# Optimization experiments

Hardware: AMD Instinct MI355X
Metric: run time of the kernel (lower is better)

Reference implementation:

```python
"""One inference step of a hybrid streaming encoder trunk (DEPTH post-norm DeepNorm layers).

Trunk: h = LN_in(x). Each layer runs two parallel head groups on the same h, using one
combined input projection and one output projection:
  mixer A: sliding-window (128, rounded out to whole 64-frame chunks) grouped-query attention
           with rotary positions and learned per-head attention sinks, in banded chunk blocks;
  mixer B: RWKV-7 time mixing (token shift, data-dependent decay, vector-valued delta-rule state).
  h = LN1(ALPHA * h + W_out [A(h) ; B(h)])
  h = LN2(ALPHA * h + W_down(gelu(g) * u)),  [g ; u] = causal_dwconv3(h W_up)
Inputs:
  x_prompt (BATCH, SEQ, D_MODEL)            first SEQ frames of new streams, positions 0..SEQ-1
  x_sample (DEC_BATCH, DEC_SEQ, D_MODEL)    next frames, positions PAST_LEN..PAST_LEN+DEC_SEQ-1
  cache_k, cache_v (DEPTH, DEC_BATCH, WINDOW, ATT_KV_HEADS, HEAD_DIM)  rotated keys / values of the newest WINDOW frames
  state_wkv (DEPTH, DEC_BATCH, RW_HEADS, HEAD_DIM, HEAD_DIM)            RWKV-7 state (value x key)
  state_shift (DEPTH, DEC_BATCH, 1, RW_COLS)                            last projected RWKV row (token shift)
  state_ffn_conv (DEPTH, DEC_BATCH, CONV_W - 1, 2 * D_FF)               last up-projected rows of the channel mixer
  then all weights.
Output tuple:
  (y_prompt (BATCH, SEQ, D_MODEL), y_sample (DEC_BATCH, DEC_SEQ, D_MODEL),
   p_k, p_v (DEPTH, BATCH, WINDOW, ATT_KV_HEADS, HEAD_DIM), p_wkv (DEPTH, BATCH, RW_HEADS, HEAD_DIM, HEAD_DIM),
   p_shift (DEPTH, BATCH, 1, RW_COLS), p_conv (DEPTH, BATCH, CONV_W - 1, 2 * D_FF),
   s_k, s_v, s_wkv, s_shift, s_conv: same layouts with DEC_BATCH)
"""
import jax, jax.numpy as jnp
from jax import lax

D_MODEL = 2048
BATCH = 4
SEQ = 2048
DEPTH = 1
DEC_BATCH = 8
DEC_SEQ = 32
PAST_LEN = 1024

CHUNK = 64
HEAD_DIM = 64
ATT_HEADS = D_MODEL // 2 // HEAD_DIM
ATT_KV_HEADS = 2
ATT_GROUP = ATT_HEADS // ATT_KV_HEADS
ATT_WIDTH = ATT_HEADS * HEAD_DIM
KV_WIDTH = ATT_KV_HEADS * HEAD_DIM
WINDOW = 128
WINDOW_CHUNKS = WINDOW // CHUNK
ROPE_THETA = 10000.0
ATT_SCALE = HEAD_DIM ** -0.5
RW_HEADS = D_MODEL // 2 // HEAD_DIM
RW_WIDTH = RW_HEADS * HEAD_DIM
DECAY_LORA = 64
AAA_LORA = 64
GATE_LORA = 160
LNX_EPS = 64e-5
ATT_SIZES = (ATT_WIDTH, KV_WIDTH, KV_WIDTH)
RW_SIZES = (RW_WIDTH, DECAY_LORA, RW_WIDTH, RW_WIDTH, AAA_LORA, GATE_LORA)
ATT_COLS = ATT_WIDTH + 2 * KV_WIDTH
RW_COLS = 3 * RW_WIDTH + DECAY_LORA + AAA_LORA + GATE_LORA
IN_COLS = ATT_COLS + RW_COLS
MIX_WIDTH = ATT_WIDTH + RW_WIDTH
D_FF = 5632
CONV_W = 3
LN_EPS = 1e-5
ALPHA = (2 * DEPTH) ** 0.25
BETA = (8 * DEPTH) ** -0.25


def layer_norm(x, g, b, eps=LN_EPS):
    xf = x.astype(jnp.float32)
    mu = jnp.mean(xf, -1, keepdims=True)
    var = jnp.mean(jnp.square(xf - mu), -1, keepdims=True)
    return ((xf - mu) * lax.rsqrt(var + eps) * g + b).astype(x.dtype)


def split_cols(p, sizes):
    out, start = [], 0
    for s in sizes:
        out.append(p[..., start:start + s])
        start += s
    return out


def rope(x, pos):
    half = HEAD_DIM // 2
    inv = ROPE_THETA ** (-jnp.arange(half, dtype=jnp.float32) / half)
    ang = pos.astype(jnp.float32)[:, None] * inv[None, :]
    cos = jnp.cos(ang)[None, :, None, :]
    sin = jnp.sin(ang)[None, :, None, :]
    xf = x.astype(jnp.float32)
    x1, x2 = xf[..., :half], xf[..., half:]
    return jnp.concatenate([x1 * cos - x2 * sin, x2 * cos + x1 * sin], -1).astype(x.dtype)


def sink_softmax(s, sink):
    m = jnp.maximum(jnp.max(s, -1), sink)
    p = jnp.exp(s - m[..., None])
    den = jnp.sum(p, -1) + jnp.exp(sink - m)
    return p / den[..., None]


def band_attention_prompt(q, k, v, sinks):
    B, T = q.shape[0], q.shape[1]
    nc = T // CHUNK
    qc = q.reshape(B, nc, CHUNK, ATT_KV_HEADS, ATT_GROUP, HEAD_DIM)

    def band(t):
        tc = t.reshape(B, nc, CHUNK, ATT_KV_HEADS, HEAD_DIM)
        tp = jnp.pad(tc, ((0, 0), (WINDOW_CHUNKS, 0), (0, 0), (0, 0), (0, 0)))
        return jnp.concatenate([tp[:, i:i + nc] for i in range(WINDOW_CHUNKS + 1)], axis=2)

    kb, vb = band(k), band(v)
    slot_chunk = jnp.repeat(jnp.arange(WINDOW_CHUNKS + 1), CHUNK)
    valid = (jnp.arange(nc)[:, None] - WINDOW_CHUNKS + slot_chunk[None, :]) >= 0
    s = jnp.einsum('bnqkgd,bnskd->bnkgqs', qc, kb, preferred_element_type=jnp.float32) * ATT_SCALE
    s = jnp.where(valid[None, :, None, None, None, :], s, -jnp.inf)
    p = sink_softmax(s, sinks.astype(jnp.float32).reshape(ATT_KV_HEADS, ATT_GROUP, 1))
    o = jnp.einsum('bnkgqs,bnskd->bnqkgd', p.astype(v.dtype), vb)
    return o.reshape(B, T, ATT_WIDTH)


def window_attention_step(q, k_new, v_new, k_buf, v_buf, sinks):
    B, T = q.shape[0], q.shape[1]
    k_all = jnp.concatenate([k_buf, k_new], axis=1)
    v_all = jnp.concatenate([v_buf, v_new], axis=1)
    qg = q.reshape(B, T, ATT_KV_HEADS, ATT_GROUP, HEAD_DIM)
    s = jnp.einsum('bqkgd,bskd->bkgqs', qg, k_all, preferred_element_type=jnp.float32) * ATT_SCALE
    p = sink_softmax(s, sinks.astype(jnp.float32).reshape(ATT_KV_HEADS, ATT_GROUP, 1))
    o = jnp.einsum('bkgqs,bskd->bqkgd', p.astype(v_all.dtype), v_all)
    return o.reshape(B, T, ATT_WIDTH), k_all[:, -WINDOW:], v_all[:, -WINDOW:]


def wkv7_scan(r, decay, k, v, a, b, s0):
    def step(S, inp):
        r_t, w_t, k_t, v_t, a_t, b_t = inp
        sa = jnp.einsum('bhij,bhj->bhi', S, a_t)
        S = S * w_t[:, :, None, :] + sa[..., None] * b_t[:, :, None, :] + v_t[..., None] * k_t[:, :, None, :]
        return S, jnp.einsum('bhij,bhj->bhi', S, r_t)

    xs = tuple(jnp.moveaxis(t, 1, 0) for t in (r, decay, k, v, a, b))
    s_last, out = lax.scan(step, s0, xs)
    return jnp.moveaxis(out, 0, 1), s_last


def token_mixer(x, pos, shift_prev, wkv0, k_buf, v_buf, lp):
    B, T = x.shape[0], x.shape[1]
    p = x @ lp['w_in']
    p_att, p_rw = p[..., :ATT_COLS], p[..., ATT_COLS:]
    q, k, v = split_cols(p_att, ATT_SIZES)
    q = rope(q.reshape(B, T, ATT_HEADS, HEAD_DIM), pos)
    k = rope(k.reshape(B, T, ATT_KV_HEADS, HEAD_DIM), pos)
    v = v.reshape(B, T, ATT_KV_HEADS, HEAD_DIM)
    if k_buf is None:
        att = band_attention_prompt(q, k, v, lp['sinks'])
        k_win, v_win = k[:, -WINDOW:], v[:, -WINDOW:]
    else:
        att, k_win, v_win = window_attention_step(q, k, v, k_buf, v_buf, lp['sinks'])
    prev = jnp.concatenate([shift_prev, p_rw[:, :-1]], axis=1)
    xs = p_rw + (prev - p_rw) * lp['mu']
    r, wd, kr, vr, ad, gd = split_cols(xs, RW_SIZES)
    w_log = -jax.nn.softplus(-(lp['w0'] + jnp.tanh(wd) @ lp['w2'])) - 0.5
    decay = jnp.exp(-jnp.exp(w_log.astype(jnp.float32)))
    a = jax.nn.sigmoid(lp['a0'] + ad @ lp['a2'])
    g = jax.nn.sigmoid(gd) @ lp['g2']

    def heads(t):
        return t.reshape(B, T, RW_HEADS, HEAD_DIM).astype(jnp.float32)

    kk = heads(kr * lp['k_k'])
    kk = kk / jnp.maximum(jnp.sqrt(jnp.sum(kk * kk, -1, keepdims=True)), 1e-12)
    kr = kr * (1.0 + (a - 1.0) * lp['k_a'])
    rh, kh, vh, ah = heads(r), heads(kr), heads(vr), heads(a)
    o, wkv_last = wkv7_scan(rh, heads(decay), kh, vh, -kk, kk * ah, wkv0.astype(jnp.float32))
    mo = jnp.mean(o, -1, keepdims=True)
    vo = jnp.mean(jnp.square(o - mo), -1, keepdims=True)
    on = ((o - mo) * lax.rsqrt(vo + LNX_EPS)).reshape(B, T, RW_WIDTH) * lp['lnx_g'] + lp['lnx_b']
    bonus = jnp.sum(rh * kh * lp['r_k'].astype(jnp.float32), -1, keepdims=True) * vh
    rw_out = ((on + bonus.reshape(B, T, RW_WIDTH)) * g).astype(x.dtype)
    mixed = jnp.concatenate([att.astype(x.dtype), rw_out], axis=-1) @ lp['w_out']
    return mixed, k_win, v_win, wkv_last.astype(wkv0.dtype), p_rw[:, -1:]


def conv_ffn(x, conv_prev, lp):
    T = x.shape[1]
    up = x @ lp['w_up']
    ext = jnp.concatenate([conv_prev, up], axis=1)
    c = lp['conv_b']
    for i in range(CONV_W):
        c = c + ext[:, i:i + T] * lp['conv_w'][i]
    gate, val = c[..., :D_FF], c[..., D_FF:]
    y = (jax.nn.gelu(gate, approximate=False) * val) @ lp['w_down']
    return y, ext[:, -(CONV_W - 1):]


def setup_inputs(seed: int = 0) -> dict:
    key = jax.random.key(seed)
    ks = jax.random.split(key, 32)
    f32 = jnp.float32
    nrm = lambda k, shape, s=1.0: (jax.random.normal(k, shape, f32) * s)
    return {
        'x_prompt': nrm(ks[0], (BATCH, SEQ, D_MODEL)),
        'x_sample': nrm(ks[1], (DEC_BATCH, DEC_SEQ, D_MODEL)),
        'cache_k': nrm(ks[2], (DEPTH, DEC_BATCH, WINDOW, ATT_KV_HEADS, HEAD_DIM)),
        'cache_v': nrm(ks[3], (DEPTH, DEC_BATCH, WINDOW, ATT_KV_HEADS, HEAD_DIM)),
        'state_wkv': nrm(ks[4], (DEPTH, DEC_BATCH, RW_HEADS, HEAD_DIM, HEAD_DIM), 0.5),
        'state_shift': nrm(ks[5], (DEPTH, DEC_BATCH, 1, RW_COLS)),
        'state_ffn_conv': nrm(ks[6], (DEPTH, DEC_BATCH, CONV_W - 1, 2 * D_FF)),
        'ln_in_g': 1.0 + nrm(ks[7], (D_MODEL,), 0.02),
        'ln_in_b': nrm(ks[8], (D_MODEL,), 0.02),
        'w_in': nrm(ks[9], (DEPTH, D_MODEL, IN_COLS), D_MODEL ** -0.5),
        'attn_sinks': nrm(ks[10], (DEPTH, ATT_HEADS)),
        'rw_mu': jax.random.uniform(ks[11], (DEPTH, RW_COLS), f32),
        'rw_w0': jax.random.uniform(ks[12], (DEPTH, RW_WIDTH), f32, -6.0, -1.0),
        'rw_w2': nrm(ks[13], (DEPTH, DECAY_LORA, RW_WIDTH), 0.1 * DECAY_LORA ** -0.5),
        'rw_a0': nrm(ks[14], (DEPTH, RW_WIDTH), 0.1),
        'rw_a2': nrm(ks[15], (DEPTH, AAA_LORA, RW_WIDTH), 0.1 * AAA_LORA ** -0.5),
        'rw_g2': nrm(ks[16], (DEPTH, GATE_LORA, RW_WIDTH), GATE_LORA ** -0.5),
        'rw_k_k': 0.85 + nrm(ks[17], (DEPTH, RW_WIDTH), 0.02),
        'rw_k_a': 1.0 + nrm(ks[18], (DEPTH, RW_WIDTH), 0.02),
        'rw_r_k': nrm(ks[19], (DEPTH, RW_HEADS, HEAD_DIM), 0.1),
        'rw_lnx_g': 1.0 + nrm(ks[20], (DEPTH, RW_WIDTH), 0.02),
        'rw_lnx_b': nrm(ks[21], (DEPTH, RW_WIDTH), 0.02),
        'w_out': nrm(ks[22], (DEPTH, MIX_WIDTH, D_MODEL), BETA * MIX_WIDTH ** -0.5),
        'ln1_g': 1.0 + nrm(ks[23], (DEPTH, D_MODEL), 0.02),
        'ln1_b': nrm(ks[24], (DEPTH, D_MODEL), 0.02),
        'ffn_w_up': nrm(ks[25], (DEPTH, D_MODEL, 2 * D_FF), D_MODEL ** -0.5),
        'ffn_conv_w': nrm(ks[26], (DEPTH, CONV_W, 2 * D_FF), CONV_W ** -0.5),
        'ffn_conv_b': nrm(ks[27], (DEPTH, 2 * D_FF), 0.02),
        'ffn_w_down': nrm(ks[28], (DEPTH, D_FF, D_MODEL), BETA * D_FF ** -0.5),
        'ln2_g': 1.0 + nrm(ks[29], (DEPTH, D_MODEL), 0.02),
        'ln2_b': nrm(ks[30], (DEPTH, D_MODEL), 0.02),
    }


def reference(x_prompt, x_sample, cache_k, cache_v, state_wkv, state_shift, state_ffn_conv,
              ln_in_g, ln_in_b, w_in, attn_sinks, rw_mu, rw_w0, rw_w2, rw_a0, rw_a2, rw_g2,
              rw_k_k, rw_k_a, rw_r_k, rw_lnx_g, rw_lnx_b, w_out, ln1_g, ln1_b,
              ffn_w_up, ffn_conv_w, ffn_conv_b, ffn_w_down, ln2_g, ln2_b):
    def layer_params(l):
        return {'w_in': w_in[l], 'sinks': attn_sinks[l], 'mu': rw_mu[l], 'w0': rw_w0[l], 'w2': rw_w2[l],
                'a0': rw_a0[l], 'a2': rw_a2[l], 'g2': rw_g2[l], 'k_k': rw_k_k[l], 'k_a': rw_k_a[l],
                'r_k': rw_r_k[l], 'lnx_g': rw_lnx_g[l], 'lnx_b': rw_lnx_b[l], 'w_out': w_out[l],
                'w_up': ffn_w_up[l], 'conv_w': ffn_conv_w[l], 'conv_b': ffn_conv_b[l], 'w_down': ffn_w_down[l]}

    def run(x, pos, layer_states):
        h = layer_norm(x, ln_in_g, ln_in_b)
        ks_, vs_, ws_, ss_, cs_ = [], [], [], [], []
        for l in range(DEPTH):
            ck, cv, cw, csh, cf = layer_states[l]
            lp = layer_params(l)
            m, kb, vb, wkv, sh = token_mixer(h, pos, csh, cw, ck, cv, lp)
            h = layer_norm(ALPHA * h + m, ln1_g[l], ln1_b[l])
            f, cb = conv_ffn(h, cf, lp)
            h = layer_norm(ALPHA * h + f, ln2_g[l], ln2_b[l])
            ks_.append(kb); vs_.append(vb); ws_.append(wkv); ss_.append(sh); cs_.append(cb)
        return h, jnp.stack(ks_), jnp.stack(vs_), jnp.stack(ws_), jnp.stack(ss_), jnp.stack(cs_)

    bp, tp = x_prompt.shape[0], x_prompt.shape[1]
    prompt_states = [(None, None,
                      jnp.zeros((bp, RW_HEADS, HEAD_DIM, HEAD_DIM), jnp.float32),
                      jnp.zeros((bp, 1, RW_COLS), x_prompt.dtype),
                      jnp.zeros((bp, CONV_W - 1, 2 * D_FF), x_prompt.dtype)) for _ in range(DEPTH)]
    y_prompt, p_k, p_v, p_wkv, p_shift, p_conv = run(x_prompt, jnp.arange(tp, dtype=jnp.int32), prompt_states)

    ts = x_sample.shape[1]
    sample_states = [(cache_k[l], cache_v[l], state_wkv[l], state_shift[l], state_ffn_conv[l]) for l in range(DEPTH)]
    y_sample, s_k, s_v, s_wkv, s_shift, s_conv = run(
        x_sample, PAST_LEN + jnp.arange(ts, dtype=jnp.int32), sample_states)
    return (y_prompt, y_sample, p_k, p_v, p_wkv, p_shift, p_conv, s_k, s_v, s_wkv, s_shift, s_conv)
```

## Files before the change

kernel.hip:

```cpp
#include <hip/hip_runtime.h>
#include <cstdio>
#include <cstdint>

#ifndef DUP_K
#define DUP_K -1
#endif
#ifndef DUP_MASK
#define DUP_MASK 0u
#endif
#define REP(k) for (int rep_ = 0; rep_ < ((DUP_K == (k) || ((DUP_MASK >> (k)) & 1u)) ? 2 : 1); ++rep_)
#ifndef MK_PER_PHASE
#define MK_PER_PHASE 0
#endif

namespace pg8 {
#define PG8_LAS __attribute__((address_space(3)))
typedef unsigned short bf16_t;
typedef short bf16x8 __attribute__((ext_vector_type(8)));
typedef float f32x4 __attribute__((ext_vector_type(4)));
typedef unsigned u32x4 __attribute__((ext_vector_type(4)));
constexpr int BM = 256, BK = 64, HALF = 128, HTB = HALF * BK * 2, STAGE_BYTES = 8 * HTB, NXCD = 8, WGM = 8;

__host__ __device__ __forceinline__ int lds_byte(int r, int c) { const int st = (r >> 4) * 2 + (c >> 5), rr = r & 15, cc = c & 31, ob = rr * 64 + cc * 2; return st * 1024 + (ob ^ (((ob >> 9) & 1) << 5)); }
__host__ __device__ __forceinline__ void stage_rc(int b, int& R, int& C) { const int st = b / 1024, sb = b % 1024, swz = sb ^ (((sb >> 9) & 1) << 5); R = (st >> 1) * 16 + swz / 64; C = (st & 1) * 32 + (swz % 64) / 2; }
__host__ __device__ __forceinline__ int perm32(int rho) { const int n = rho >> 4, i = rho & 15; return 8 * (i >> 2) + 4 * n + (i & 3); }

struct Unit { int pm, pn, kt0, nt, ks; };
struct Gemm { const bf16_t* A; const bf16_t* Bt; int M, N, K, lda, ldb; };

struct StaticOrder {
    int nM, nN, nwg, G, c, ntf;
    __host__ __device__ void init(int M, int N, int G_, int c_, int K_ = 2048) { nM = M / BM; nN = N / BM; nwg = nM * nN; G = G_; c = c_; ntf = K_ / BK; }
    __host__ __device__ bool next(int i, Unit& u) const {
        u.kt0 = 0; u.nt = ntf; u.ks = 0;
        const long L = (long)i * G + c; if (L >= nwg) return false;
        int wgid = (int)L; { const int q = nwg / NXCD, r = nwg % NXCD, xcd = wgid % NXCD, off = wgid / NXCD; wgid = (xcd < r ? xcd * (q + 1) : r * (q + 1) + (xcd - r) * q) + off; }
        const int nig = WGM * nN, gid = wgid / nig, fm = gid * WGM, gsz = (nM - fm) < WGM ? (nM - fm) : WGM;
        u.pm = fm + ((wgid % nig) % gsz); u.pn = (wgid % nig) / gsz; return true;
    }
};

struct SubOrder {
    int pm, nN, S, ntp, G, c;
    __host__ __device__ void init(int pm_, int N, int K, int S_, int G_, int c_) { pm = pm_; nN = N / BM; S = S_; ntp = K / BK / S_; G = G_; c = c_; }
    __host__ __device__ bool next(int i, Unit& u) const {
        const long j = (long)i * G + c; if (j >= nN * S) return false;
        u.pm = pm; u.pn = (int)j % nN; u.ks = (int)j / nN; u.kt0 = u.ks * ntp; u.nt = ntp; return true;
    }
};
__device__ __forceinline__ unsigned cvt_pk_bf16(float lo, float hi) { unsigned r; asm volatile("v_cvt_pk_bf16_f32 %0, %1, %2" : "=v"(r) : "v"(lo), "v"(hi)); return r; }
typedef float f32x2 __attribute__((ext_vector_type(2)));
__device__ __forceinline__ f32x2 gelu_pk(f32x2 v) {
    const f32x2 av = __builtin_elementwise_abs(v), d = av * 0.2316418882f + 1.0f;
    f32x2 t; t.x = __builtin_amdgcn_rcpf(d.x); t.y = __builtin_amdgcn_rcpf(d.y);
    f32x2 q = t * 0.5307027145f + (-0.7265760135f); q = q * t + 0.7107068705f; q = q * t + (-0.142248368f); q = q * t + 0.127414796f; q = q * t;
    const f32x2 s = (v * v) * (-0.72134752044f);
    f32x2 e; e.x = __builtin_amdgcn_exp2f(s.x); e.y = __builtin_amdgcn_exp2f(s.y);
    const f32x2 m = v * (q * e), r = v - m;
    f32x2 o; o.x = v.x < 0.f ? m.x : r.x; o.y = v.y < 0.f ? m.y : r.y; return o;
}

template <class Epi, class Sched, bool ALIGN_EPI = false, bool SP2 = false>
__device__ __forceinline__ void gemm_phase(PG8_LAS unsigned char* lds, const Gemm g, const Sched& S, const Epi& E) {
    int tid_ = threadIdx.x; asm volatile("" : "+v"(tid_));
    const int tid = tid_, wid = __builtin_amdgcn_readfirstlane(tid >> 6), lane = tid & 63, wr = wid >> 2, wc = wid & 3, fr = lane & 15, fq = lane >> 4;
    unsigned voffA[2], voffB[2];
#pragma unroll
    for (int i = 0; i < 2; ++i) { int R, C; stage_rc(tid * 16 + i * 8192, R, C); const int Rb = Epi::PERM ? ((R & ~31) + perm32(R & 31)) : R;
        voffA[i] = (unsigned)(R * g.lda + C) * 2u; voffB[i] = (unsigned)(Rb * g.ldb + C) * 2u; }
    const size_t kstep = (size_t)(BK * 2);
    const size_t hstepA = (size_t)HALF * g.lda * 2, hstepB = (size_t)HALF * g.ldb * 2;
    const size_t tstepA = 2 * hstepA, tstepB = 2 * hstepB;
    const unsigned ldsw = (unsigned)wid * 1024u;
    const int aoff = lds_byte(wr * 64 + fr, fq * 8), boff = lds_byte(wc * 32 + fr, fq * 8);
#define PG8_SA(b, h) (((b) * 2 + (h)) * HTB)
#define PG8_SB(b, h) ((4 + (b) * 2 + (h)) * HTB)
#define PG8_STAGE(bufoff, gbase, voff) do { _Pragma("unroll") for (int _i = 0; _i < 2; ++_i) \
        __builtin_amdgcn_global_load_lds((const unsigned*)((const char*)(gbase) + (voff)[_i]), (PG8_LAS unsigned*)(lds + (bufoff) + ldsw + _i * 8192), 16, 0, 0); } while (0)
#define PG8_LDA(dst, b, h) do { _Pragma("unroll") for (int m = 0; m < 4; ++m) _Pragma("unroll") for (int k = 0; k < 2; ++k) dst[m][k] = *(const PG8_LAS bf16x8*)(lds + PG8_SA(b, h) + aoff + m * 2048 + k * 1024); } while (0)
#define PG8_LDB(dst, b, h) do { _Pragma("unroll") for (int n = 0; n < 2; ++n) _Pragma("unroll") for (int k = 0; k < 2; ++k) dst[n][k] = *(const PG8_LAS bf16x8*)(lds + PG8_SB(b, h) + boff + n * 2048 + k * 1024); } while (0)
#define PG8_MMA(ai, bj, At, Bt) do { __builtin_amdgcn_s_setprio(1); _Pragma("unroll") for (int m = 0; m < 4; ++m) _Pragma("unroll") for (int n = 0; n < 2; ++n) _Pragma("unroll") for (int k = 0; k < 2; ++k) \
        acc[ai][bj][m][n] = __builtin_amdgcn_mfma_f32_16x16x32_bf16(Bt[n][k], At[m][k], acc[ai][bj][m][n], 0, 0, 0); __builtin_amdgcn_s_setprio(0); } while (0)
#define PG8_WAIT_V(n) asm volatile("s_waitcnt vmcnt(" #n ")" ::: "memory")
#define PG8_WAIT_L(n) asm volatile("s_waitcnt lgkmcnt(" #n ")" ::: "memory")
#define PG8_BAR __builtin_amdgcn_s_barrier()
#define PG8_SCHED __builtin_amdgcn_sched_barrier(0)
    Unit cur, nxt; int ui = 0;
    if (!S.next(0, cur)) return;
    f32x4 acc[2][2][4][2];
#pragma unroll
    for (int a = 0; a < 2; ++a)
#pragma unroll
        for (int b = 0; b < 2; ++b)
#pragma unroll
            for (int m = 0; m < 4; ++m)
#pragma unroll
                for (int n = 0; n < 2; ++n) acc[a][b][m][n] = (f32x4){0.f, 0.f, 0.f, 0.f};
    bf16x8 At[4][2], B0[2][2], B1[2][2];
    int nt = cur.nt;
    const char* cA = (const char*)g.A + (size_t)cur.pm * tstepA + (size_t)cur.kt0 * kstep; const char* cB = (const char*)g.Bt + (size_t)cur.pn * tstepB + (size_t)cur.kt0 * kstep;
    if constexpr (SP2) {
        PG8_STAGE(PG8_SB(0, 0), cB, voffB); PG8_STAGE(PG8_SB(0, 1), cB + hstepB, voffB); PG8_STAGE(PG8_SA(0, 0), cA, voffA); PG8_STAGE(PG8_SA(0, 1), cA + hstepA, voffA);
        if (wr == 1) PG8_BAR;
        PG8_WAIT_V(2); PG8_BAR;
        PG8_STAGE(PG8_SB(1, 0), cB + kstep, voffB); PG8_STAGE(PG8_SA(1, 0), cA + kstep, voffA); PG8_STAGE(PG8_SB(1, 1), cB + hstepB + kstep, voffB);
        PG8_WAIT_V(6); PG8_BAR;
    } else {
        PG8_STAGE(PG8_SB(0, 0), cB, voffB); PG8_STAGE(PG8_SA(0, 0), cA, voffA); PG8_STAGE(PG8_SB(0, 1), cB + hstepB, voffB); PG8_STAGE(PG8_SA(0, 1), cA + hstepA, voffA);
        if (wr == 1) PG8_BAR;
        PG8_WAIT_V(4); PG8_BAR;
        PG8_STAGE(PG8_SB(1, 0), cB + kstep, voffB); PG8_STAGE(PG8_SA(1, 0), cA + kstep, voffA); PG8_STAGE(PG8_SB(1, 1), cB + hstepB + kstep, voffB);
        PG8_WAIT_V(6); PG8_BAR;
    }
    for (;;) {
        const bool has_next = S.next(ui + 1, nxt);
        const char* nA = has_next ? (const char*)g.A + (size_t)nxt.pm * tstepA + (size_t)nxt.kt0 * kstep : cA; const char* nB = has_next ? (const char*)g.Bt + (size_t)nxt.pn * tstepB + (size_t)nxt.kt0 * kstep : cB;
        for (int t = 0; t < nt; t += 2) {
            const bool last = (t == nt - 2);
            const char* a1 = cA + (size_t)(t + 1) * kstep;
            const char* a2 = last ? nA : cA + (size_t)(t + 2) * kstep; const char* b2 = last ? nB : cB + (size_t)(t + 2) * kstep;
            const char* a3 = a2 + kstep; const char* b3 = b2 + kstep;
            if constexpr (SP2) {
            PG8_LDB(B0, 0, 0); PG8_LDB(B1, 0, 1); PG8_SCHED; PG8_LDA(At, 0, 0); PG8_STAGE(PG8_SA(1, 1), a1 + hstepA, voffA);
            PG8_WAIT_V(8); PG8_WAIT_L(0); PG8_BAR; PG8_MMA(0, 0, At, B0); PG8_MMA(0, 1, At, B1); PG8_BAR; PG8_SCHED;
            PG8_LDA(At, 0, 1); PG8_STAGE(PG8_SB(0, 0), b2, voffB); PG8_STAGE(PG8_SB(0, 1), b2 + hstepB, voffB); PG8_STAGE(PG8_SA(0, 0), a2, voffA);
            PG8_WAIT_V(8); PG8_WAIT_L(0); PG8_BAR; PG8_MMA(1, 0, At, B0); PG8_MMA(1, 1, At, B1); PG8_BAR; PG8_SCHED;
            PG8_LDB(B0, 1, 0); PG8_LDB(B1, 1, 1); PG8_SCHED; PG8_LDA(At, 1, 0); PG8_STAGE(PG8_SA(0, 1), a2 + hstepA, voffA);
            PG8_WAIT_V(8); PG8_WAIT_L(0); PG8_BAR; PG8_MMA(0, 0, At, B0); PG8_MMA(0, 1, At, B1); PG8_BAR; PG8_SCHED;
            PG8_LDA(At, 1, 1); PG8_STAGE(PG8_SB(1, 0), b3, voffB); PG8_STAGE(PG8_SB(1, 1), b3 + hstepB, voffB); PG8_STAGE(PG8_SA(1, 0), a3, voffA);
            PG8_WAIT_V(8); PG8_WAIT_L(0); PG8_BAR; PG8_MMA(1, 0, At, B0); PG8_MMA(1, 1, At, B1); PG8_BAR; PG8_SCHED;
            } else {
            PG8_LDB(B0, 0, 0); PG8_SCHED; PG8_LDA(At, 0, 0); PG8_STAGE(PG8_SA(1, 1), a1 + hstepA, voffA);
            PG8_WAIT_L(8); PG8_BAR; PG8_WAIT_L(0); PG8_MMA(0, 0, At, B0); PG8_BAR; PG8_SCHED;
            PG8_LDB(B1, 0, 1); PG8_STAGE(PG8_SB(0, 0), b2, voffB);
            PG8_BAR; PG8_WAIT_L(0); PG8_MMA(0, 1, At, B1); PG8_BAR;
            PG8_LDA(At, 0, 1); PG8_STAGE(PG8_SA(0, 0), a2, voffA);
            PG8_BAR; PG8_WAIT_L(0); PG8_MMA(1, 0, At, B0); PG8_BAR; PG8_SCHED;
            PG8_STAGE(PG8_SB(0, 1), b2 + hstepB, voffB);
            PG8_WAIT_V(6); PG8_BAR; PG8_MMA(1, 1, At, B1); PG8_BAR;
            PG8_LDB(B0, 1, 0); PG8_SCHED; PG8_LDA(At, 1, 0); PG8_STAGE(PG8_SA(0, 1), a2 + hstepA, voffA);
            PG8_WAIT_L(8); PG8_BAR; PG8_WAIT_L(0); PG8_MMA(0, 0, At, B0); PG8_BAR; PG8_SCHED;
            PG8_LDB(B1, 1, 1); PG8_STAGE(PG8_SB(1, 0), b3, voffB);
            PG8_BAR; PG8_WAIT_L(0); PG8_MMA(0, 1, At, B1); PG8_BAR;
            PG8_LDA(At, 1, 1); PG8_STAGE(PG8_SA(1, 0), a3, voffA);
            PG8_BAR; PG8_WAIT_L(0); PG8_MMA(1, 0, At, B0); PG8_BAR; PG8_SCHED;
            PG8_STAGE(PG8_SB(1, 1), b3 + hstepB, voffB);
            PG8_WAIT_V(6); PG8_BAR; PG8_MMA(1, 1, At, B1); PG8_BAR;
            }
        }
        if constexpr (ALIGN_EPI) { if (wr == 0) PG8_BAR; }
        E(acc, cur, wr, wc, fr, fq);
        if (!has_next) break;
#pragma unroll
        for (int a = 0; a < 2; ++a)
#pragma unroll
            for (int b = 0; b < 2; ++b)
#pragma unroll
                for (int m = 0; m < 4; ++m)
#pragma unroll
                    for (int n = 0; n < 2; ++n) acc[a][b][m][n] = (f32x4){0.f, 0.f, 0.f, 0.f};
        cur = nxt; cA = nA; cB = nB; nt = cur.nt; ++ui;
        if constexpr (ALIGN_EPI) { if (wr == 1) PG8_BAR; }
    }
    PG8_WAIT_V(0);
    if constexpr (!ALIGN_EPI) { if (wr == 0) PG8_BAR; }
    PG8_BAR;
#undef PG8_SA
#undef PG8_SB
#undef PG8_STAGE
#undef PG8_LDA
#undef PG8_LDB
#undef PG8_MMA
#undef PG8_WAIT_V
#undef PG8_WAIT_L
#undef PG8_BAR
#undef PG8_SCHED
}
}

constexpr int NWAVES = 8;
constexpr int DM = 2048, NTOK = 8448, NPROMPT = 8192;
constexpr int INC = 4640, N1 = 4864, RWC = 3360, PRW_LD = 3584, DFF = 5632, NUP = 11264;
constexpr float LN_EPS = 1e-5f, LNX_EPS = 64e-5f;
constexpr float ALPHA = 1.189207115002721f;
constexpr int RC_R = 0, RC_WD = 1024, RC_K = 1088, RC_V = 2112, RC_AD = 3136, RC_GD = 3200;
constexpr size_t O_Y = 0, O_PK = 17301504, O_PV = 17367040, O_PWKV = 17432576, O_PSHIFT = 17694720, O_PCONV = 17708160,
                 O_SK = 17798272, O_SV = 17929344, O_SWKV = 18060416, O_SSHIFT = 18584704, O_SCONV = 18611584;
constexpr size_t MiB = 1u << 20;
constexpr size_t QMiB = 1u << 18;
constexpr size_t WS_CTL = 0, CTL_ZERO_BYTES = 1 * MiB;
constexpr size_t WS_BT1 = 1 * MiB;
constexpr size_t WS_BT4 = 1 * MiB;
constexpr size_t WS_H0B = 23 * MiB;
constexpr size_t WS_REC = 23 * MiB;
constexpr size_t WS_G   = 188 * MiB;
constexpr size_t WS_SLAB = 23 * MiB;
constexpr size_t WS_UP  = 23 * MiB;
constexpr size_t WS_PRW = 818 * QMiB;
constexpr size_t WS_BT3 = 818 * QMiB;
constexpr size_t WS_O   = 994 * QMiB;
constexpr size_t WS_H1B = 994 * QMiB;
constexpr size_t WS_ALORA = 1049 * QMiB;
constexpr size_t WS_ASIG = 1082 * QMiB;
constexpr size_t WS_VCOPY = 287 * MiB;
constexpr size_t WS_ACT = 818 * QMiB;
constexpr size_t WS_BT2 = 1218 * QMiB;
constexpr size_t WS_MIX = 1250 * QMiB;
constexpr size_t WS_KB  = 1382 * QMiB;
constexpr size_t KB_SAMP = (size_t)NPROMPT * 128;
constexpr size_t WS_VT  = WS_KB + (KB_SAMP + 8 * 160 * 128) * 2;
constexpr size_t VT_SAMP = (size_t)4 * 128 * 2048;
constexpr size_t WS_ROPE = WS_VT + (VT_SAMP + 8 * 128 * 160) * 2;
constexpr size_t WS_RKR = WS_ROPE + 2048 * 64 * 4;
constexpr size_t WS_END = WS_RKR + (size_t)NTOK * 16 * 4;
constexpr size_t WS_BTD = 1214 * QMiB;
constexpr size_t WS_BTA = WS_BTD + 1024 * 128 * 2;
constexpr size_t WS_BTG = WS_BTA + 1024 * 128 * 2;
static_assert(WS_BTG + 1024 * 256 * 2 <= 1218 * QMiB, "lora weights below bt2");
static_assert(WS_END <= 352 * MiB, "ws map");
static_assert(WS_ALORA >= WS_PRW + (size_t)NTOK * PRW_LD * 2, "alora after prw");
static_assert(WS_ACT + (size_t)NTOK * DFF * 2 <= WS_BT2, "act below bt2");
static_assert(WS_VCOPY + (size_t)NTOK * 1024 * 2 <= WS_BTD, "vcopy below lora weights");
static_assert(WS_REC + (size_t)NTOK * 16 * 320 * 4 <= WS_G, "rec below g");
static_assert(WS_UP + (size_t)NTOK * NUP * 2 <= WS_BT3, "up below bt3");
constexpr int CW_BAR = 4096;

constexpr int RING_BYTES = 131072;
constexpr int LDSCTL_OFF = RING_BYTES, MISC_OFF = LDSCTL_OFF + 320;
constexpr int LDS_BYTES = 147456;

#define GAS __attribute__((address_space(1)))
#define LAS __attribute__((address_space(3)))
typedef unsigned short bf16;
typedef unsigned v4u __attribute__((ext_vector_type(4)));
typedef unsigned v2u __attribute__((ext_vector_type(2)));
typedef float f32x4 __attribute__((ext_vector_type(4)));
typedef float f32x2 __attribute__((ext_vector_type(2)));
typedef float f32x16 __attribute__((ext_vector_type(16)));
typedef short bf16x8 __attribute__((ext_vector_type(8)));
typedef short s16x4 __attribute__((ext_vector_type(4)));
typedef GAS unsigned gu32;
#define RLX_AGENT __ATOMIC_RELAXED, __HIP_MEMORY_SCOPE_AGENT
#define LDS_WAIT() asm volatile("s_waitcnt lgkmcnt(0)" ::: "memory")
#define VM_WAIT() asm volatile("s_waitcnt vmcnt(0)" ::: "memory")
__device__ __forceinline__ unsigned f2bf(float f) { unsigned u = __builtin_bit_cast(unsigned, f); return (u + 0x7fffu + ((u >> 16) & 1u)) >> 16; }
__device__ __forceinline__ unsigned pk2(float lo, float hi) { return f2bf(lo) | (f2bf(hi) << 16); }
__device__ __forceinline__ float bf_lo(unsigned w) { return __builtin_bit_cast(float, w << 16); }
__device__ __forceinline__ float bf_hi(unsigned w) { return __builtin_bit_cast(float, w & 0xffff0000u); }

#define XB_TMO      128
#define XB_XCNT(j)  (256  + 64 * (j))
#define XB_XSUB(j)  (1280 + 64 * (j))
#define XB_XGEN(j)  (2304 + 64 * (j))
#define XB_TOP      3328
#define XB_TOPGEN   3392
#define XCD_BAR_WORDS 3456
#define XB_SPIN_CAP (1u << 18)
__device__ __forceinline__ unsigned xb_ld(unsigned* p)              { return __hip_atomic_load(p, __ATOMIC_RELAXED, __HIP_MEMORY_SCOPE_AGENT); }
__device__ __forceinline__ unsigned xb_add(unsigned* p, unsigned v) { return __hip_atomic_fetch_add(p, v, __ATOMIC_RELAXED, __HIP_MEMORY_SCOPE_AGENT); }
__device__ __forceinline__ unsigned xb_xcc_id() { return (unsigned)__builtin_amdgcn_s_getreg((3 << 11) | 20) & 0xFu; }
#define XB_SPIN(cond, bar) do { unsigned _sp = 0; while (cond) { __builtin_amdgcn_s_sleep(1); \
    if ((++_sp & 255u) == 0u) { if (xb_ld(&(bar)[XB_TMO])) break; if (_sp > XB_SPIN_CAP) { atomicAdd(&(bar)[XB_TMO], 1u); break; } } } } while (0)
struct XcdBarrier { unsigned* bar; unsigned x; volatile LAS unsigned* st; };
__device__ __forceinline__ XcdBarrier xcd_barrier_post(unsigned* bar, volatile LAS unsigned* st) {
    XcdBarrier b; b.bar = bar; b.x = xb_xcc_id(); b.st = st;
    if (threadIdx.x == 0) (void)xb_add(&bar[XB_XCNT(b.x)], 1u);
    return b;
}
__device__ __forceinline__ void xcd_barrier_complete(unsigned* bar, unsigned x, unsigned& nloc, unsigned& nx) {
    const unsigned G = gridDim.x * gridDim.y * gridDim.z;
    unsigned sum, cnt, mine, sp = 0u;
    for (;;) {
        sum = 0u; cnt = 0u; mine = 0u;
#pragma unroll
        for (unsigned j = 0; j < 16; ++j) { const unsigned c = xb_ld(&bar[XB_XCNT(j)]); sum += c; cnt += (c > 0u) ? 1u : 0u; mine = (j == x) ? c : mine; }
        if (sum == G) break;
        __builtin_amdgcn_s_sleep(1);
        if ((++sp & 255u) == 0u) { if (xb_ld(&bar[XB_TMO])) break; if (sp > XB_SPIN_CAP) { atomicAdd(&bar[XB_TMO], 1u); break; } }
    }
    nloc = mine > 0u ? mine : 1u; nx = cnt > 0u ? cnt : 1u;
}
__device__ __forceinline__ void xcd_barrier(const XcdBarrier& b) {
    asm volatile("s_waitcnt vmcnt(0)" ::: "memory");
    __syncthreads();
    if (threadIdx.x == 0) {
        unsigned* bar = b.bar;
        __builtin_amdgcn_s_waitcnt(0);
        unsigned nloc = b.st[0], nx = b.st[1];
        if (nloc == 0u) { xcd_barrier_complete(bar, b.x, nloc, nx); b.st[0] = nloc; b.st[1] = nx; }
        const unsigned old = xb_add(&bar[XB_XSUB(b.x)], 1u);
        const unsigned gen = old / nloc;
        if (old + 1u == (gen + 1u) * nloc) {
            __builtin_amdgcn_fence(__ATOMIC_RELEASE, "agent");
            asm volatile("s_waitcnt vmcnt(0)" ::: "memory");
            const unsigned og = xb_add(&bar[XB_TOP], 1u);
            const unsigned tg = og / nx;
            if (og + 1u == (tg + 1u) * nx) xb_add(&bar[XB_TOPGEN], 1u);
            else XB_SPIN(xb_ld(&bar[XB_TOPGEN]) == tg, bar);
            __builtin_amdgcn_fence(__ATOMIC_ACQUIRE, "agent");
            xb_add(&bar[XB_XGEN(b.x)], 1u);
            asm volatile("s_waitcnt vmcnt(0)" ::: "memory");
        } else {
            XB_SPIN(xb_ld(&bar[XB_XGEN(b.x)]) == gen, bar);
            __builtin_amdgcn_fence(__ATOMIC_ACQUIRE, "agent");
            asm volatile("s_waitcnt vmcnt(0)" ::: "memory");
        }
    }
    __syncthreads();
}

struct RowInfo { int seq, t, L, pos; };
__device__ __forceinline__ RowInfo rowinfo(int m) {
    RowInfo r;
    if (m < NPROMPT) { r.seq = m >> 11; r.t = m & 2047; r.L = 2048; r.pos = r.t; }
    else { const int q = m - NPROMPT; r.seq = 4 + (q >> 5); r.t = q & 31; r.L = 32; r.pos = 1024 + r.t; }
    return r;
}
__device__ __forceinline__ float wave_sum(float v) {
#pragma unroll
    for (int o = 1; o < 64; o <<= 1) v += __shfl_xor(v, o);
    return v;
}
template <int CTRL> __device__ __forceinline__ float dppmov(float v) {
    return __builtin_bit_cast(float, __builtin_amdgcn_update_dpp(0, __builtin_bit_cast(int, v), CTRL, 0xF, 0xF, true));
}
__device__ __forceinline__ float reduce16(float v) {
    v += dppmov<0xB1>(v); v += dppmov<0x4E>(v); v += dppmov<0x141>(v); v += dppmov<0x140>(v);
    return v;
}
__device__ __forceinline__ float sigmoidf_(float z) { return 1.0f / (1.0f + __expf(-z)); }
__device__ __forceinline__ int rho_of_d(int d) { return 8 * ((d & 31) >> 2) + 4 * (d >> 5) + (d & 3); }

__device__ __forceinline__ const float* inptr(int k) {
    const char __attribute__((address_space(4)))* kp = (const char __attribute__((address_space(4)))*)__builtin_amdgcn_kernarg_segment_ptr();
    asm volatile("" : "+s"(kp));
    return *(const float* const __attribute__((address_space(4)))*)(kp + 8 * k);
}
struct Frame {
    LAS unsigned char* lds;
    volatile LAS unsigned* MISC;
    gu32* ctl;
    int wave, vcu, G;
    float* out;
    unsigned char* ws;
};

template <int MAPMODE>
__device__ __forceinline__ void transpose_item(const float* W, int K, int N, bf16* WT, LAS float* scr, int item, int lane) {
    const int nblk = N / 32, kb = item / nblk, nb = item % nblk, k0 = 64 * kb, n0 = 32 * nb;
#pragma unroll 8
    for (int i = 0; i < 32; ++i) { const int kk = 2 * i + (lane >> 5); scr[kk * 33 + (lane & 31)] = W[(size_t)(k0 + kk) * N + n0 + (lane & 31)]; }
    LDS_WAIT(); asm volatile("" ::: "memory");
    const int c = lane & 7;
#pragma unroll
    for (int j = 0; j < 4; ++j) { const int n = (lane >> 3) + 8 * j; const LAS float* s = scr + (8 * c) * 33 + n;
        v4u o; o.x = pk2(s[0 * 33], s[1 * 33]); o.y = pk2(s[2 * 33], s[3 * 33]); o.z = pk2(s[4 * 33], s[5 * 33]); o.w = pk2(s[6 * 33], s[7 * 33]);
        int row = n0 + n;
        if (MAPMODE == 1) { if (row < 1152) row = (row & ~63) | rho_of_d(row & 63); }
        *(GAS v4u*)(WT + (size_t)row * K + k0 + 8 * c) = o; }
    LDS_WAIT(); asm volatile("" ::: "memory");
}
template <bool WF, bool WB>
__device__ __forceinline__ void ln_row(const float* src, const float* g, const float* b, float* dstf, bf16* dstb, int lane, const float* slab = nullptr, int nslab = 0) {
    const GAS f32x4* xr = (const GAS f32x4*)src + lane;
    f32x4 v[8]; float s = 0.f;
#pragma unroll
    for (int j = 0; j < 8; ++j) v[j] = xr[64 * j];
    if (nslab > 0) {
#pragma unroll
        for (int j = 0; j < 8; ++j) v[j] = v[j] * ALPHA;
        for (int k = 0; k < nslab; ++k) { const GAS f32x4* sr = (const GAS f32x4*)(slab + (size_t)k * 256 * DM) + lane;
#pragma unroll
            for (int j = 0; j < 8; ++j) v[j] = v[j] + sr[64 * j]; }
    }
#pragma unroll
    for (int j = 0; j < 8; ++j) s += (v[j].x + v[j].y) + (v[j].z + v[j].w);
    const float mean = wave_sum(s) * (1.f / DM); float s2 = 0.f;
#pragma unroll
    for (int j = 0; j < 8; ++j) { v[j] = v[j] - mean; s2 += (v[j].x * v[j].x + v[j].y * v[j].y) + (v[j].z * v[j].z + v[j].w * v[j].w); }
    const float rstd = 1.f / sqrtf(wave_sum(s2) * (1.f / DM) + LN_EPS);
#pragma unroll
    for (int j = 0; j < 8; ++j) {
        const f32x4 gg = ((const GAS f32x4*)g)[lane + 64 * j], bb = ((const GAS f32x4*)b)[lane + 64 * j];
        const f32x4 o = v[j] * rstd * gg + bb;
        if (WF) ((GAS f32x4*)dstf)[lane + 64 * j] = o;
        if (WB) { v2u w; w.x = pk2(o.x, o.y); w.y = pk2(o.z, o.w); ((GAS v2u*)dstb)[lane + 64 * j] = w; }
    }
}
__device__ __forceinline__ const float* xrow_ptr(const Frame& F, int m) { return m < NPROMPT ? inptr(0) + (size_t)m * DM : inptr(1) + (size_t)(m - NPROMPT) * DM; }

__device__ __forceinline__ void phase_p0(Frame& F) {
    LAS float* scr = (LAS float*)(F.lds + F.wave * 16384);
    const int gw = F.vcu * NWAVES + F.wave, NGW = F.G * NWAVES;
    const int gt = gw * 64 + ((int)threadIdx.x & 63), NGT = NGW * 64;
    bf16* bt1 = (bf16*)(F.ws + WS_BT1); bf16* bt2 = (bf16*)(F.ws + WS_BT2);
    constexpr int I_IN = (DM / 64) * (INC / 32), I_OUT = (DM / 64) * (DM / 32);
    for (int it = gw; it < I_IN + I_OUT; it += NGW) {
        if (it < I_IN) transpose_item<1>(inptr(9), DM, INC, bt1, scr, it, ((int)threadIdx.x & 63));
        else transpose_item<0>(inptr(22), DM, DM, bt2, scr, it - I_IN, ((int)threadIdx.x & 63));
    }
    { GAS v4u* z = (GAS v4u*)(bt1 + (size_t)INC * DM); const int nz = (N1 - INC) * DM * 2 / 16;
      for (int i = gt; i < nz; i += NGT) z[i] = (v4u){0u, 0u, 0u, 0u}; }
    { bf16* btd = (bf16*)(F.ws + WS_BTD); bf16* bta = (bf16*)(F.ws + WS_BTA); bf16* btg = (bf16*)(F.ws + WS_BTG);
      for (int i = gt; i < 1024 * 128; i += NGT) { const int n = i >> 7, k = i & 127;
          btd[i] = (bf16)(k < 64 ? f2bf(inptr(13)[k * 1024 + n]) : 0u); bta[i] = (bf16)(k < 64 ? f2bf(inptr(15)[k * 1024 + n]) : 0u); }
      for (int i = gt; i < 1024 * 256; i += NGT) { const int n = i >> 8, k = i & 255; btg[i] = (bf16)(k < 160 ? f2bf(inptr(16)[k * 1024 + n]) : 0u); } }
    { float* rope = (float*)(F.ws + WS_ROPE);
      for (int i = gt; i < 2048 * 32; i += NGT) { const int pos = i >> 5, f = i & 31;
          const float inv = powf(10000.0f, -(float)f / 32.0f); const float ang = (float)pos * inv; float sn, cs; sincosf(ang, &sn, &cs);
          rope[pos * 64 + f] = cs; rope[pos * 64 + 32 + f] = sn; } }
    { const float* ck = inptr(2); const float* cv = inptr(3);
      for (int i = gt; i < 8 * 96 * 128 / 4; i += NGT) { const int sb = i / (96 * 32), r = i % (96 * 32);
          ((GAS f32x4*)(F.out + O_SK + (size_t)sb * 128 * 128))[r] = ((const GAS f32x4*)(ck + (size_t)sb * 128 * 128 + 32 * 128))[r];
          ((GAS f32x4*)(F.out + O_SV + (size_t)sb * 128 * 128))[r] = ((const GAS f32x4*)(cv + (size_t)sb * 128 * 128 + 32 * 128))[r]; } }
    { const float* ck = inptr(2); const float* cv = inptr(3); bf16* kb = (bf16*)(F.ws + WS_KB) + KB_SAMP; bf16* vt = (bf16*)(F.ws + WS_VT) + VT_SAMP;
      for (int i = gt; i < 8 * 128 * 128; i += NGT) { const int sb = i >> 14, key = (i >> 7) & 127, c = i & 127, kvh = c >> 6, d = c & 63;
          kb[((size_t)sb * 160 + key) * 128 + kvh * 64 + rho_of_d(d)] = (bf16)f2bf(ck[i]);
          vt[((size_t)sb * 128 + c) * 160 + key] = (bf16)f2bf(cv[i]); } }
    { bf16* h0b = (bf16*)(F.ws + WS_H0B);
      for (int m = gw; m < NTOK; m += NGW) ln_row<true, true>(xrow_ptr(F, m), inptr(7), inptr(8), F.out + O_Y + (size_t)m * DM, h0b + (size_t)m * DM, ((int)threadIdx.x & 63)); }
}

using pg8::Unit;
#define EPI_ROWS_BEGIN  _Pragma("unroll") for (int ai = 0; ai < 2; ++ai) _Pragma("unroll") for (int m = 0; m < 4; ++m) { const int row = u.pm * 256 + ai * 128 + wr * 64 + m * 16 + fr;
#define EPI_ROWS_END }
struct EpiIn {
    static constexpr bool PERM = true;
    bf16* mix; bf16* kb; bf16* vb; bf16* prw; const float* rope; float* out;
    __device__ __forceinline__ void operator()(const f32x4 (&acc)[2][2][4][2], const Unit& u, int wr, int wc, int fr, int fq) const {
        const int cw = wc * 32 + 8 * fq;
        if (u.pn < 4) {
            const int d0 = 4 * (((cw & 63) >> 3));
            EPI_ROWS_BEGIN
                const RowInfo ri = rowinfo(row);
                const f32x4 cs = *(const GAS f32x4*)(rope + ri.pos * 64 + d0), sn = *(const GAS f32x4*)(rope + ri.pos * 64 + 32 + d0);
#pragma unroll
                for (int bj = 0; bj < 2; ++bj) {
                    const f32x4 x1 = acc[ai][bj][m][0], x2 = acc[ai][bj][m][1];
                    const f32x4 o1 = (x1 * cs - x2 * sn) * 0.125f, o2 = (x2 * cs + x1 * sn) * 0.125f;
                    v4u w; w.x = pk2(o1.x, o1.y); w.y = pk2(o1.z, o1.w); w.z = pk2(o2.x, o2.y); w.w = pk2(o2.z, o2.w);
                    *(GAS v4u*)(mix + (size_t)row * DM + u.pn * 256 + bj * 128 + cw) = w;
                }
            EPI_ROWS_END
        } else if (u.pn == 4) {
            const int kvh = cw >> 6, d0 = 4 * ((cw & 63) >> 3);
            EPI_ROWS_BEGIN
                const RowInfo ri = rowinfo(row);
                const int wrow = ri.t - (ri.L - 128);
                const bool smp = ri.seq >= 4;
                float* ok = !smp ? out + O_PK + (size_t)ri.seq * 128 * 128 : out + O_SK + (size_t)(ri.seq - 4) * 128 * 128;
                float* ov = !smp ? out + O_PV + (size_t)ri.seq * 128 * 128 : out + O_SV + (size_t)(ri.seq - 4) * 128 * 128;
                {
                    const f32x4 cs = *(const GAS f32x4*)(rope + ri.pos * 64 + d0), sn = *(const GAS f32x4*)(rope + ri.pos * 64 + 32 + d0);
                    const f32x4 x1 = acc[ai][0][m][0], x2 = acc[ai][0][m][1];
                    const f32x4 o1 = x1 * cs - x2 * sn, o2 = x2 * cs + x1 * sn;
                    v4u w; w.x = pk2(o1.x, o1.y); w.y = pk2(o1.z, o1.w); w.z = pk2(o2.x, o2.y); w.w = pk2(o2.z, o2.w);
                    bf16* kdst = !smp ? kb + (size_t)row * 128 + cw : kb + KB_SAMP + ((size_t)(ri.seq - 4) * 160 + 128 + ri.t) * 128 + cw;
                    *(GAS v4u*)kdst = w;
                    if (wrow >= 0) { *(GAS f32x4*)(ok + (size_t)wrow * 128 + kvh * 64 + d0) = o1; *(GAS f32x4*)(ok + (size_t)wrow * 128 + kvh * 64 + 32 + d0) = o2; }
                }
                {
                    const f32x4 x1 = acc[ai][1][m][0], x2 = acc[ai][1][m][1];
                    bf16* vdst = !smp ? vb + ((size_t)ri.seq * 128 + cw) * 2048 + ri.t : vb + VT_SAMP + ((size_t)(ri.seq - 4) * 128 + cw) * 160 + 128 + ri.t;
                    const size_t ldv = !smp ? 2048 : 160;
                    vdst[0 * ldv] = (bf16)f2bf(x1.x); vdst[1 * ldv] = (bf16)f2bf(x1.y); vdst[2 * ldv] = (bf16)f2bf(x1.z); vdst[3 * ldv] = (bf16)f2bf(x1.w);
                    vdst[4 * ldv] = (bf16)f2bf(x2.x); vdst[5 * ldv] = (bf16)f2bf(x2.y); vdst[6 * ldv] = (bf16)f2bf(x2.z); vdst[7 * ldv] = (bf16)f2bf(x2.w);
                    if (wrow >= 0) { *(GAS f32x4*)(ov + (size_t)wrow * 128 + cw) = x1; *(GAS f32x4*)(ov + (size_t)wrow * 128 + cw + 4) = x2; }
                }
            EPI_ROWS_END
        } else {
            EPI_ROWS_BEGIN
                const RowInfo ri = rowinfo(row);
                float* osh = (ri.seq < 4) ? out + O_PSHIFT + (size_t)ri.seq * RWC : out + O_SSHIFT + (size_t)(ri.seq - 4) * RWC;
#pragma unroll
                for (int bj = 0; bj < 2; ++bj) {
                    const int col = (u.pn - 5) * 256 + bj * 128 + cw;
                    if (col < RWC) {
                        const f32x4 x1 = acc[ai][bj][m][0], x2 = acc[ai][bj][m][1];
                        v4u w; w.x = pk2(x1.x, x1.y); w.y = pk2(x1.z, x1.w); w.z = pk2(x2.x, x2.y); w.w = pk2(x2.z, x2.w);
                        *(GAS v4u*)(prw + (size_t)row * PRW_LD + col) = w;
                        if (ri.t == ri.L - 1) { *(GAS f32x4*)(osh + col) = x1; *(GAS f32x4*)(osh + col + 4) = x2; }
                    }
                }
            EPI_ROWS_END
        }
    }
};
struct EpiDecay {
    static constexpr bool PERM = true;
    float* rec; const float* w0;
    __device__ __forceinline__ void operator()(const f32x4 (&acc)[2][2][4][2], const Unit& u, int wr, int wc, int fr, int fq) const {
        EPI_ROWS_BEGIN
#pragma unroll
            for (int bj = 0; bj < 2; ++bj) {
                const int c = u.pn * 256 + bj * 128 + wc * 32 + 8 * fq, h = c >> 6, j = c & 63;
                float* dst = rec + ((size_t)row * 16 + h) * 320 + 2 * 64 + j;
#pragma unroll
                for (int n = 0; n < 2; ++n) { const f32x4 z = acc[ai][bj][m][n] + *(const GAS f32x4*)(w0 + c + 4 * n); f32x4 o;
                    o.x = __expf(-0.6065306597126334f * sigmoidf_(z.x)); o.y = __expf(-0.6065306597126334f * sigmoidf_(z.y));
                    o.z = __expf(-0.6065306597126334f * sigmoidf_(z.z)); o.w = __expf(-0.6065306597126334f * sigmoidf_(z.w));
                    *(GAS f32x4*)(dst + 4 * n) = o; }
            }
        EPI_ROWS_END
    }
};
template <int MODE>
struct EpiVec {
    static constexpr bool PERM = true;
    bf16* dst; const float* bias;
    __device__ __forceinline__ void operator()(const f32x4 (&acc)[2][2][4][2], const Unit& u, int wr, int wc, int fr, int fq) const {
        EPI_ROWS_BEGIN
#pragma unroll
            for (int bj = 0; bj < 2; ++bj) {
                const int c = u.pn * 256 + bj * 128 + wc * 32 + 8 * fq;
                f32x4 x1 = acc[ai][bj][m][0], x2 = acc[ai][bj][m][1];
                if (MODE == 0) { x1 = x1 + *(const GAS f32x4*)(bias + c); x2 = x2 + *(const GAS f32x4*)(bias + c + 4);
                    x1.x = sigmoidf_(x1.x); x1.y = sigmoidf_(x1.y); x1.z = sigmoidf_(x1.z); x1.w = sigmoidf_(x1.w);
                    x2.x = sigmoidf_(x2.x); x2.y = sigmoidf_(x2.y); x2.z = sigmoidf_(x2.z); x2.w = sigmoidf_(x2.w); }
                v4u w; w.x = pk2(x1.x, x1.y); w.y = pk2(x1.z, x1.w); w.z = pk2(x2.x, x2.y); w.w = pk2(x2.z, x2.w);
                *(GAS v4u*)(dst + (size_t)row * 1024 + c) = w;
            }
        EPI_ROWS_END
    }
};
struct EpiRes {
    static constexpr bool PERM = true;
    float* y;
    __device__ __forceinline__ void operator()(const f32x4 (&acc)[2][2][4][2], const Unit& u, int wr, int wc, int fr, int fq) const {
        EPI_ROWS_BEGIN
#pragma unroll
            for (int bj = 0; bj < 2; ++bj) {
                const int c = u.pn * 256 + bj * 128 + wc * 32 + 8 * fq;
                GAS f32x4* p = (GAS f32x4*)(y + (size_t)row * DM + c);
                const f32x4 r0 = p[0], r1 = p[1];
                p[0] = r0 * ALPHA + acc[ai][bj][m][0]; p[1] = r1 * ALPHA + acc[ai][bj][m][1];
            }
        EPI_ROWS_END
    }
};
struct EpiSlab {
    static constexpr bool PERM = true;
    float* slab;
    __device__ __forceinline__ void operator()(const f32x4 (&acc)[2][2][4][2], const Unit& u, int wr, int wc, int fr, int fq) const {
        float* sl = slab + (size_t)u.ks * 256 * DM;
#pragma unroll
        for (int ai = 0; ai < 2; ++ai)
#pragma unroll
            for (int m = 0; m < 4; ++m) { const int lr = ai * 128 + wr * 64 + m * 16 + fr;
#pragma unroll
                for (int bj = 0; bj < 2; ++bj) { const int c = u.pn * 256 + bj * 128 + wc * 32 + 8 * fq; GAS f32x4* p = (GAS f32x4*)(sl + (size_t)lr * DM + c); p[0] = acc[ai][bj][m][0]; p[1] = acc[ai][bj][m][1]; } }
    }
};
struct EpiUp {
    static constexpr bool PERM = true;
    bf16* up; float* out;
    __device__ __forceinline__ void operator()(const f32x4 (&acc)[2][2][4][2], const Unit& u, int wr, int wc, int fr, int fq) const {
        EPI_ROWS_BEGIN
            const RowInfo ri = rowinfo(row);
            const int cr = ri.t - (ri.L - 2);
            float* oc = (ri.seq < 4) ? out + O_PCONV + (size_t)ri.seq * 2 * NUP : out + O_SCONV + (size_t)(ri.seq - 4) * 2 * NUP;
#pragma unroll
            for (int bj = 0; bj < 2; ++bj) {
                const int c = u.pn * 256 + bj * 128 + wc * 32 + 8 * fq;
                const f32x4 x1 = acc[ai][bj][m][0], x2 = acc[ai][bj][m][1];
                v4u w; w.x = pk2(x1.x, x1.y); w.y = pk2(x1.z, x1.w); w.z = pk2(x2.x, x2.y); w.w = pk2(x2.z, x2.w);
                *(GAS v4u*)(up + (size_t)row * NUP + c) = w;
                if (cr >= 0) { *(GAS f32x4*)(oc + (size_t)cr * NUP + c) = x1; *(GAS f32x4*)(oc + (size_t)cr * NUP + c + 4) = x2; }
            }
        EPI_ROWS_END
    }
};

__device__ __forceinline__ void phase_prep_a(Frame& F) {
    const int gw = F.vcu * NWAVES + F.wave, NGW = F.G * NWAVES, l = ((int)threadIdx.x & 63);
    const bf16* prw = (const bf16*)(F.ws + WS_PRW); bf16* al = (bf16*)(F.ws + WS_ALORA);
    const float* mu = inptr(11); const float* sshift = inptr(5);
    int src = -1, mode = 0;
    if (l < 8) { src = RC_WD + 8 * l; mode = 1; } else if (l >= 16 && l < 24) { src = RC_AD + 8 * (l - 16); mode = 2; } else if (l >= 32 && l < 52) { src = RC_GD + 8 * (l - 32); mode = 3; }
    for (int m = gw; m < NTOK; m += NGW) {
        v4u o = (v4u){0u, 0u, 0u, 0u};
        if (src >= 0) {
            const RowInfo ri = rowinfo(m);
            const v4u pc = *(const GAS v4u*)(prw + (size_t)m * PRW_LD + src);
            float p[8] = {bf_lo(pc.x), bf_hi(pc.x), bf_lo(pc.y), bf_hi(pc.y), bf_lo(pc.z), bf_hi(pc.z), bf_lo(pc.w), bf_hi(pc.w)};
            float pv[8];
            if (ri.t > 0) { const v4u pp = *(const GAS v4u*)(prw + (size_t)(m - 1) * PRW_LD + src);
                pv[0] = bf_lo(pp.x); pv[1] = bf_hi(pp.x); pv[2] = bf_lo(pp.y); pv[3] = bf_hi(pp.y); pv[4] = bf_lo(pp.z); pv[5] = bf_hi(pp.z); pv[6] = bf_lo(pp.w); pv[7] = bf_hi(pp.w); }
            else if (ri.seq >= 4) {
#pragma unroll
                for (int i = 0; i < 8; ++i) pv[i] = sshift[(size_t)(ri.seq - 4) * RWC + src + i]; }
            else {
#pragma unroll
                for (int i = 0; i < 8; ++i) pv[i] = 0.f; }
            float x[8];
#pragma unroll
            for (int i = 0; i < 8; ++i) { const float xs = p[i] + (pv[i] - p[i]) * mu[src + i];
                x[i] = mode == 1 ? tanhf(xs) : (mode == 3 ? sigmoidf_(xs) : xs); }
            o.x = pk2(x[0], x[1]); o.y = pk2(x[2], x[3]); o.z = pk2(x[4], x[5]); o.w = pk2(x[6], x[7]);
        }
        *(GAS v4u*)(al + (size_t)m * 512 + 8 * l) = o;
    }
}

__device__ __forceinline__ void phase_prep_b(Frame& F) {
    const int gw = F.vcu * NWAVES + F.wave, NGW = F.G * NWAVES, l = ((int)threadIdx.x & 63);
    const bf16* prw = (const bf16*)(F.ws + WS_PRW); const bf16* asig = (const bf16*)(F.ws + WS_ASIG);
    float* rec = (float*)(F.ws + WS_REC); bf16* vcopy = (bf16*)(F.ws + WS_VCOPY); float* rkr = (float*)(F.ws + WS_RKR);
    const float* mu = inptr(11); const float* sshift = inptr(5);
    for (int it = gw; it < NTOK * 4; it += NGW) {
        const int m = it >> 2, q4 = it & 3, c = 256 * q4 + 4 * l, h = c >> 6, j = c & 63;
        const RowInfo ri = rowinfo(m);
        float xr[4], xk[4], xv[4];
#pragma unroll
        for (int part = 0; part < 3; ++part) {
            const int col = (part == 0 ? RC_R : (part == 1 ? RC_K : RC_V)) + c;
            const v2u pc = *(const GAS v2u*)(prw + (size_t)m * PRW_LD + col);
            const float p[4] = {bf_lo(pc.x), bf_hi(pc.x), bf_lo(pc.y), bf_hi(pc.y)};
            float pv[4];
            if (ri.t > 0) { const v2u pp = *(const GAS v2u*)(prw + (size_t)(m - 1) * PRW_LD + col); pv[0] = bf_lo(pp.x); pv[1] = bf_hi(pp.x); pv[2] = bf_lo(pp.y); pv[3] = bf_hi(pp.y); }
            else if (ri.seq >= 4) { const f32x4 s = *(const GAS f32x4*)(sshift + (size_t)(ri.seq - 4) * RWC + col); pv[0] = s.x; pv[1] = s.y; pv[2] = s.z; pv[3] = s.w; }
            else { pv[0] = pv[1] = pv[2] = pv[3] = 0.f; }
            const f32x4 mm = *(const GAS f32x4*)(mu + col);
            const float mv[4] = {mm.x, mm.y, mm.z, mm.w};
#pragma unroll
            for (int i = 0; i < 4; ++i) { const float xs = p[i] + (pv[i] - p[i]) * mv[i]; if (part == 0) xr[i] = xs; else if (part == 1) xk[i] = xs; else xv[i] = xs; }
        }
        const v2u ac = *(const GAS v2u*)(asig + (size_t)m * 1024 + c);
        const float a[4] = {bf_lo(ac.x), bf_hi(ac.x), bf_lo(ac.y), bf_hi(ac.y)};
        const f32x4 kkw = *(const GAS f32x4*)(inptr(17) + c), kaw = *(const GAS f32x4*)(inptr(18) + c), rkw = *(const GAS f32x4*)(inptr(19) + c);
        const float kkv[4] = {kkw.x, kkw.y, kkw.z, kkw.w}, kav[4] = {kaw.x, kaw.y, kaw.z, kaw.w}, rkv[4] = {rkw.x, rkw.y, rkw.z, rkw.w};
        float kk[4], kp[4]; float ss = 0.f, rs = 0.f;
#pragma unroll
        for (int i = 0; i < 4; ++i) { kk[i] = xk[i] * kkv[i]; ss += kk[i] * kk[i]; kp[i] = xk[i] * (1.0f + (a[i] - 1.0f) * kav[i]); rs += xr[i] * kp[i] * rkv[i]; }
        ss = reduce16(ss); rs = reduce16(rs);
        const float inv = 1.0f / fmaxf(sqrtf(ss), 1e-12f);
        float* rp = rec + ((size_t)m * 16 + h) * 320 + j;
        f32x4 A, B;
        A.x = -kk[0] * inv; A.y = -kk[1] * inv; A.z = -kk[2] * inv; A.w = -kk[3] * inv;
        B.x = -A.x * a[0]; B.y = -A.y * a[1]; B.z = -A.z * a[2]; B.w = -A.w * a[3];
        *(GAS f32x4*)(rp) = A;
        *(GAS f32x4*)(rp + 64) = (f32x4){xr[0], xr[1], xr[2], xr[3]};
        *(GAS f32x4*)(rp + 192) = B;
        *(GAS f32x4*)(rp + 256) = (f32x4){kp[0], kp[1], kp[2], kp[3]};
        v2u vw; vw.x = pk2(xv[0], xv[1]); vw.y = pk2(xv[2], xv[3]);
        *(GAS v2u*)(vcopy + (size_t)m * 1024 + c) = vw;
        if ((l & 15) == 0) rkr[m * 16 + h] = rs;
    }
}

__device__ __forceinline__ void attn_item(Frame& F, int item) {
    const bf16* kb = (const bf16*)(F.ws + WS_KB); const bf16* vt = (const bf16*)(F.ws + WS_VT); bf16* mix = (bf16*)(F.ws + WS_MIX);
    const int lane = (int)threadIdx.x & 63, r = lane & 31, h = lane >> 5;
    int row0, nqt, nkt, hq; const bf16* K0; const bf16* V0; int ldv;
    if (item < 2048) { const int b = item >> 9, n = (item >> 4) & 31; hq = item & 15; row0 = b * 2048 + 64 * n; nqt = 2; const int back = n < 2 ? n : 2; nkt = 2 * (back + 1);
        K0 = kb + (size_t)(row0 - 64 * back) * 128; V0 = vt + (size_t)b * 128 * 2048 + (64 * (n - back)); ldv = 2048; }
    else { const int j = item - 2048, sb = j >> 4; hq = j & 15; row0 = NPROMPT + 32 * sb; nqt = 1; nkt = 5; K0 = kb + KB_SAMP + (size_t)sb * 160 * 128; V0 = vt + VT_SAMP + (size_t)sb * 128 * 160; ldv = 160; }
    const int kvh = hq >> 3;
    K0 += kvh * 64; V0 += (size_t)kvh * 64 * ldv;
    const float sink = inptr(10)[hq];
    for (int qt = 0; qt < nqt; ++qt) {
        bf16* qrow = mix + (size_t)(row0 + 32 * qt + r) * DM + hq * 64;
        bf16x8 qf[4];
#pragma unroll
        for (int ds = 0; ds < 4; ++ds) qf[ds] = *(const GAS bf16x8*)(qrow + 16 * ds + 8 * h);
        f32x16 X[6];
#pragma unroll
        for (int kt = 0; kt < 6; ++kt) {
#pragma unroll
            for (int e = 0; e < 16; ++e) X[kt][e] = 0.f;
            if (kt < nkt) {
#pragma unroll
                for (int ds = 0; ds < 4; ++ds) { const bf16x8 kf = *(const GAS bf16x8*)(K0 + (size_t)(32 * kt + r) * 128 + 16 * ds + 8 * h);
                    X[kt] = __builtin_amdgcn_mfma_f32_32x32x16_bf16(kf, qf[ds], X[kt], 0, 0, 0); }
            }
        }
        float mx = sink;
#pragma unroll
        for (int kt = 0; kt < 6; ++kt) if (kt < nkt) {
#pragma unroll
            for (int e = 0; e < 16; ++e) mx = fmaxf(mx, X[kt][e]); }
        mx = fmaxf(mx, __shfl_xor(mx, 32));
        float sum = 0.f;
#pragma unroll
        for (int kt = 0; kt < 6; ++kt) if (kt < nkt) {
#pragma unroll
            for (int e = 0; e < 16; ++e) { const float p = __expf(X[kt][e] - mx); X[kt][e] = p; sum += p; } }
        sum += __shfl_xor(sum, 32);
        const float invden = 1.0f / (sum + __expf(sink - mx));
        f32x16 O[2];
#pragma unroll
        for (int dt = 0; dt < 2; ++dt)
#pragma unroll
            for (int e = 0; e < 16; ++e) O[dt][e] = 0.f;
#pragma unroll
        for (int kt = 0; kt < 6; ++kt) if (kt < nkt) {
#pragma unroll
            for (int s = 0; s < 2; ++s) {
                v4u pw; pw.x = pk2(X[kt][8 * s + 0], X[kt][8 * s + 1]); pw.y = pk2(X[kt][8 * s + 2], X[kt][8 * s + 3]); pw.z = pk2(X[kt][8 * s + 4], X[kt][8 * s + 5]); pw.w = pk2(X[kt][8 * s + 6], X[kt][8 * s + 7]);
                const bf16x8 pb = __builtin_bit_cast(bf16x8, pw);
#pragma unroll
                for (int dt = 0; dt < 2; ++dt) {
                    const bf16* vp = V0 + (size_t)(32 * dt + r) * ldv + 32 * kt + 16 * s + 4 * h;
                    const v2u a0 = *(const GAS v2u*)(vp), a1 = *(const GAS v2u*)(vp + 8);
                    v4u aw; aw.x = a0.x; aw.y = a0.y; aw.z = a1.x; aw.w = a1.y;
                    O[dt] = __builtin_amdgcn_mfma_f32_32x32x16_bf16(__builtin_bit_cast(bf16x8, aw), pb, O[dt], 0, 0, 0);
                }
            }
        }
#pragma unroll
        for (int dt = 0; dt < 2; ++dt)
#pragma unroll
            for (int g4 = 0; g4 < 4; ++g4) {
                v2u w; w.x = pk2(O[dt][4 * g4 + 0] * invden, O[dt][4 * g4 + 1] * invden); w.y = pk2(O[dt][4 * g4 + 2] * invden, O[dt][4 * g4 + 3] * invden);
                *(GAS v2u*)(qrow + 32 * dt + 8 * g4 + 4 * h) = w;
            }
    }
}

constexpr int SC_BUF = 32 * 5 * 64 * 4 + 32 * 16 * 4;
constexpr int HELP_OFF = 90112, HELP_STRIDE = 8704;
__device__ __forceinline__ void grp_barrier(volatile LAS unsigned* cnt, unsigned& epoch) {
    epoch += 4u;
    asm volatile("s_waitcnt vmcnt(0) lgkmcnt(0)" ::: "memory");
    if (((int)threadIdx.x & 63) == 0) __hip_atomic_fetch_add((LAS unsigned*)cnt, 1u, __ATOMIC_RELAXED, __HIP_MEMORY_SCOPE_WORKGROUP);
    for (unsigned sp = 0; (int)(*cnt - epoch) < 0 && sp < (1u << 24); ++sp) __builtin_amdgcn_s_sleep(1);
    asm volatile("" ::: "memory");
}
__device__ __forceinline__ void scan_job(Frame& F, int m0, int T, int hh, int q, const float* s_in, float* s_out, unsigned& epoch) {
    const float* rec = (const float*)(F.ws + WS_REC); const bf16* vcopy = (const bf16*)(F.ws + WS_VCOPY); float* og = (float*)(F.ws + WS_O);
    volatile LAS unsigned* cnt = F.MISC + 16;
    const int tid = (int)threadIdx.x & 255, lane = tid & 63, wave = F.wave;
    const int st = tid >> 3, p8 = tid & 7;
    const int nch = T / 32;
    f32x4 rg[5][2]; float vr[2];
#define SC_LOAD(c_) do { const size_t m_ = (size_t)(m0 + 32 * (c_) + st); const float* rp_ = rec + (m_ * 16 + hh) * 320 + p8 * 4; \
        _Pragma("unroll") for (int k = 0; k < 5; ++k) { rg[k][0] = *(const GAS f32x4*)(rp_ + k * 64); rg[k][1] = *(const GAS f32x4*)(rp_ + k * 64 + 32); } \
        vr[0] = __builtin_bit_cast(float, (unsigned)vcopy[m_ * 1024 + hh * 64 + 16 * q + p8] << 16); vr[1] = __builtin_bit_cast(float, (unsigned)vcopy[m_ * 1024 + hh * 64 + 16 * q + p8 + 8] << 16); } while (0)
#define SC_WRITE(b_) do { LAS float* buf_ = (LAS float*)(F.lds + (b_) * SC_BUF); \
        _Pragma("unroll") for (int k = 0; k < 5; ++k) { *(LAS f32x4*)(buf_ + (st * 5 + k) * 64 + p8 * 4) = rg[k][0]; *(LAS f32x4*)(buf_ + (st * 5 + k) * 64 + p8 * 4 + 32) = rg[k][1]; } \
        buf_[32 * 320 + st * 16 + p8] = vr[0]; buf_[32 * 320 + st * 16 + p8 + 8] = vr[1]; } while (0)
    const int rgp = lane >> 4, cl = lane & 15, irow = 16 * q + 4 * wave + rgp, j0 = 4 * cl;
    f32x4 S = (f32x4){0.f, 0.f, 0.f, 0.f};
    if (s_in) S = *(const GAS f32x4*)(s_in + (size_t)irow * 64 + j0);
    grp_barrier(cnt, epoch);
    SC_LOAD(0); SC_WRITE(0);
    if (nch > 1) SC_LOAD(1);
    for (int c = 0; c < nch; ++c) {
        grp_barrier(cnt, epoch);
        if (c + 1 < nch) SC_WRITE((c + 1) & 1);
        if (c + 2 < nch) SC_LOAD(c + 2);
        {
            const LAS float* buf = (const LAS float*)(F.lds + (c & 1) * SC_BUF);
            const LAS float* bp = buf + j0;
            const LAS float* vp = buf + 32 * 320 + 4 * wave + rgp;
            float* op = og + (size_t)(m0 + 32 * c + cl) * 1024 + hh * 64 + irow;
            f32x4 A = *(const LAS f32x4*)(bp), R = *(const LAS f32x4*)(bp + 64), W = *(const LAS f32x4*)(bp + 128), B = *(const LAS f32x4*)(bp + 192), Kv = *(const LAS f32x4*)(bp + 256);
            float v = vp[0], ov = 0.f, pprev = 0.f;
            f32x2 S01 = (f32x2){S.x, S.y}, S23 = (f32x2){S.z, S.w};
#pragma unroll
            for (int s = 0; s < 32; ++s) {
                f32x4 nA, nR, nW, nB, nK; float nv;
                if (s < 31) { const LAS float* np = bp + (s + 1) * 320;
                    nA = *(const LAS f32x4*)(np); nR = *(const LAS f32x4*)(np + 64); nW = *(const LAS f32x4*)(np + 128); nB = *(const LAS f32x4*)(np + 192); nK = *(const LAS f32x4*)(np + 256); nv = vp[(s + 1) * 16]; }
                __builtin_amdgcn_sched_barrier(0);
                f32x2 t = S01 * (f32x2){A.x, A.y}; t = S23 * (f32x2){A.z, A.w} + t;
                const f32x2 c01 = S01 * (f32x2){W.x, W.y} + (f32x2){Kv.x, Kv.y} * v, c23 = S23 * (f32x2){W.z, W.w} + (f32x2){Kv.z, Kv.w} * v;
                const float sa = reduce16(t.x + t.y);
                if (s > 0) { const float po = reduce16(pprev); ov = (cl == ((s - 1) & 15)) ? po : ov; if (((s - 1) & 15) == 15) op[(size_t)(s - 16) * 1024] = ov; }
                S01 = (f32x2){B.x, B.y} * sa + c01; S23 = (f32x2){B.z, B.w} * sa + c23;
                f32x2 u = S01 * (f32x2){R.x, R.y}; u = S23 * (f32x2){R.z, R.w} + u;
                pprev = u.x + u.y;
                if (s < 31) { A = nA; R = nR; W = nW; B = nB; Kv = nK; v = nv; }
            }
            { const float po = reduce16(pprev); ov = (cl == 15) ? po : ov; op[(size_t)16 * 1024] = ov; }
            S = (f32x4){S01.x, S01.y, S23.x, S23.y};
        }
    }
    *(GAS f32x4*)(s_out + (size_t)irow * 64 + j0) = S;
#undef SC_LOAD
#undef SC_WRITE
}

__device__ __forceinline__ void phase_scan(Frame& F) {
    if (F.wave < 4) {
        unsigned epoch = 0u;
        __builtin_amdgcn_s_setprio(3);
        REP(5) for (int j = F.vcu; j < 256; j += F.G) {
            const int chain = j >> 2, q = j & 3, b = chain >> 4, hh = chain & 15;
            scan_job(F, b * 2048, 2048, hh, q, nullptr, F.out + O_PWKV + ((size_t)(b * 16 + hh)) * 4096, epoch);
        }
        for (int j = F.vcu; j < 512; j += F.G) {
            const int chain = j >> 2, q = j & 3, sb = chain >> 4, hh = chain & 15;
            scan_job(F, NPROMPT + 32 * sb, 32, hh, q, inptr(4) + ((size_t)(sb * 16 + hh)) * 4096, F.out + O_SWKV + ((size_t)(sb * 16 + hh)) * 4096, epoch);
        }
        __builtin_amdgcn_s_setprio(0);
    } else {
        const int hw = F.wave - 4, ghw = F.vcu * 4 + hw, NH = F.G * 4;
        for (int it = ghw; it < 2048 + 128; it += NH) attn_item(F, it);
        LAS float* scr = (LAS float*)(F.lds + HELP_OFF + hw * HELP_STRIDE);
        bf16* bt3 = (bf16*)(F.ws + WS_BT3); bf16* bt4 = (bf16*)(F.ws + WS_BT4);
        constexpr int I_UP = (DM / 64) * (NUP / 32), I_DN = (DFF / 64) * (DM / 32);
        REP(13) for (int it = ghw; it < I_UP + I_DN; it += NH) {
            if (it < I_UP) transpose_item<0>(inptr(25), DM, NUP, bt3, scr, it, (int)threadIdx.x & 63);
            else transpose_item<0>(inptr(28), DFF, DM, bt4, scr, it - I_UP, (int)threadIdx.x & 63);
        }
    }
}

__device__ __forceinline__ void phase_post(Frame& F) {
    const int gw = F.vcu * NWAVES + F.wave, NGW = F.G * NWAVES, l = ((int)threadIdx.x & 63);
    const float* og = (const float*)(F.ws + WS_O); const bf16* vcopy = (const bf16*)(F.ws + WS_VCOPY); const bf16* gb = (const bf16*)(F.ws + WS_G);
    const float* rkr = (const float*)(F.ws + WS_RKR); bf16* mix = (bf16*)(F.ws + WS_MIX);
    for (int it = gw; it < NTOK * 4; it += NGW) {
        const int m = it >> 2, q4 = it & 3, c = 256 * q4 + 4 * l, h = c >> 6;
        const f32x4 o = *(const GAS f32x4*)(og + (size_t)m * 1024 + c);
        const float mo = reduce16((o.x + o.y) + (o.z + o.w)) * (1.0f / 64.0f);
        const f32x4 d = o - mo;
        const float vo = reduce16((d.x * d.x + d.y * d.y) + (d.z * d.z + d.w * d.w)) * (1.0f / 64.0f);
        const float rstd = 1.0f / sqrtf(vo + LNX_EPS);
        const f32x4 lg = *(const GAS f32x4*)(inptr(20) + c), lb = *(const GAS f32x4*)(inptr(21) + c);
        const v2u vc = *(const GAS v2u*)(vcopy + (size_t)m * 1024 + c), gc = *(const GAS v2u*)(gb + (size_t)m * 1024 + c);
        const f32x4 v = (f32x4){bf_lo(vc.x), bf_hi(vc.x), bf_lo(vc.y), bf_hi(vc.y)}, g = (f32x4){bf_lo(gc.x), bf_hi(gc.x), bf_lo(gc.y), bf_hi(gc.y)};
        const float bs = rkr[m * 16 + h];
        const f32x4 res = (d * rstd * lg + lb + v * bs) * g;
        v2u w; w.x = pk2(res.x, res.y); w.y = pk2(res.z, res.w);
        *(GAS v2u*)(mix + (size_t)m * DM + 1024 + c) = w;
    }
}

template <bool WB>
__device__ __forceinline__ void phase_ln(Frame& F, const float* g, const float* b, bf16* dstb, int nslab) {
    const int gw = F.vcu * NWAVES + F.wave, NGW = F.G * NWAVES;
    const float* slab = (const float*)(F.ws + WS_SLAB);
    for (int m = NTOK - 1 - gw; m >= 0; m -= NGW) { float* y = F.out + O_Y + (size_t)m * DM;
        const bool sm = m >= NPROMPT;
        ln_row<true, WB>(y, g, b, y, WB ? dstb + (size_t)m * DM : nullptr, ((int)threadIdx.x & 63), sm ? slab + (size_t)(m - NPROMPT) * DM : nullptr, sm ? nslab : 0); }
}

__device__ __forceinline__ void phase_conv(Frame& F) {
    const int gw = F.vcu * NWAVES + F.wave, NGW = F.G * NWAVES, l = ((int)threadIdx.x & 63);
    const bf16* up = (const bf16*)(F.ws + WS_UP); bf16* act = (bf16*)(F.ws + WS_ACT);
    const float* cw = inptr(26); const float* cb = inptr(27); const float* sconv = inptr(6);
    constexpr int NRUN = NTOK / 16, NCG = DFF / 512;
    for (int it = gw; it < NRUN * NCG; it += NGW) {
        const int run = it / NCG, cgp = it % NCG, m0 = run * 16, j0 = cgp * 512 + 8 * l;
        const RowInfo ri = rowinfo(m0);
        float wg[3][8], wv[3][8], bg[8], bv[8];
#pragma unroll
        for (int i = 0; i < 3; ++i)
#pragma unroll
            for (int e = 0; e < 8; e += 4) { const f32x4 a = *(const GAS f32x4*)(cw + (size_t)i * NUP + j0 + e), b = *(const GAS f32x4*)(cw + (size_t)i * NUP + DFF + j0 + e);
                wg[i][e] = a.x; wg[i][e + 1] = a.y; wg[i][e + 2] = a.z; wg[i][e + 3] = a.w; wv[i][e] = b.x; wv[i][e + 1] = b.y; wv[i][e + 2] = b.z; wv[i][e + 3] = b.w; }
#pragma unroll
        for (int e = 0; e < 8; e += 4) { const f32x4 a = *(const GAS f32x4*)(cb + j0 + e), b = *(const GAS f32x4*)(cb + DFF + j0 + e);
            bg[e] = a.x; bg[e + 1] = a.y; bg[e + 2] = a.z; bg[e + 3] = a.w; bv[e] = b.x; bv[e + 1] = b.y; bv[e + 2] = b.z; bv[e + 3] = b.w; }
        float g2[8], g1[8], v2[8], v1[8];
        if (ri.t == 0) {
            if (ri.seq >= 4) { const float* sp = sconv + (size_t)(ri.seq - 4) * 2 * NUP;
#pragma unroll
                for (int e = 0; e < 8; ++e) { g2[e] = sp[j0 + e]; v2[e] = sp[DFF + j0 + e]; g1[e] = sp[NUP + j0 + e]; v1[e] = sp[NUP + DFF + j0 + e]; } }
            else {
#pragma unroll
                for (int e = 0; e < 8; ++e) { g2[e] = v2[e] = g1[e] = v1[e] = 0.f; } }
        } else {
            const v4u a2 = *(const GAS v4u*)(up + (size_t)(m0 - 2) * NUP + j0), b2 = *(const GAS v4u*)(up + (size_t)(m0 - 2) * NUP + DFF + j0);
            const v4u a1 = *(const GAS v4u*)(up + (size_t)(m0 - 1) * NUP + j0), b1 = *(const GAS v4u*)(up + (size_t)(m0 - 1) * NUP + DFF + j0);
            g2[0] = bf_lo(a2.x); g2[1] = bf_hi(a2.x); g2[2] = bf_lo(a2.y); g2[3] = bf_hi(a2.y); g2[4] = bf_lo(a2.z); g2[5] = bf_hi(a2.z); g2[6] = bf_lo(a2.w); g2[7] = bf_hi(a2.w);
            v2[0] = bf_lo(b2.x); v2[1] = bf_hi(b2.x); v2[2] = bf_lo(b2.y); v2[3] = bf_hi(b2.y); v2[4] = bf_lo(b2.z); v2[5] = bf_hi(b2.z); v2[6] = bf_lo(b2.w); v2[7] = bf_hi(b2.w);
            g1[0] = bf_lo(a1.x); g1[1] = bf_hi(a1.x); g1[2] = bf_lo(a1.y); g1[3] = bf_hi(a1.y); g1[4] = bf_lo(a1.z); g1[5] = bf_hi(a1.z); g1[6] = bf_lo(a1.w); g1[7] = bf_hi(a1.w);
            v1[0] = bf_lo(b1.x); v1[1] = bf_hi(b1.x); v1[2] = bf_lo(b1.y); v1[3] = bf_hi(b1.y); v1[4] = bf_lo(b1.z); v1[5] = bf_hi(b1.z); v1[6] = bf_lo(b1.w); v1[7] = bf_hi(b1.w);
        }
#pragma unroll 2
        for (int rr = 0; rr < 16; ++rr) {
            const size_t m = (size_t)(m0 + rr);
            const v4u a0 = *(const GAS v4u*)(up + m * NUP + j0), b0 = *(const GAS v4u*)(up + m * NUP + DFF + j0);
            float g0[8], v0[8];
            g0[0] = bf_lo(a0.x); g0[1] = bf_hi(a0.x); g0[2] = bf_lo(a0.y); g0[3] = bf_hi(a0.y); g0[4] = bf_lo(a0.z); g0[5] = bf_hi(a0.z); g0[6] = bf_lo(a0.w); g0[7] = bf_hi(a0.w);
            v0[0] = bf_lo(b0.x); v0[1] = bf_hi(b0.x); v0[2] = bf_lo(b0.y); v0[3] = bf_hi(b0.y); v0[4] = bf_lo(b0.z); v0[5] = bf_hi(b0.z); v0[6] = bf_lo(b0.w); v0[7] = bf_hi(b0.w);
            float res[8];
#pragma unroll
            for (int e = 0; e < 8; e += 2) {
                f32x2 cg, cv;
                cg.x = bg[e] + wg[0][e] * g2[e] + wg[1][e] * g1[e] + wg[2][e] * g0[e]; cg.y = bg[e + 1] + wg[0][e + 1] * g2[e + 1] + wg[1][e + 1] * g1[e + 1] + wg[2][e + 1] * g0[e + 1];
                cv.x = bv[e] + wv[0][e] * v2[e] + wv[1][e] * v1[e] + wv[2][e] * v0[e]; cv.y = bv[e + 1] + wv[0][e + 1] * v2[e + 1] + wv[1][e + 1] * v1[e + 1] + wv[2][e + 1] * v0[e + 1];
                const f32x2 ge = pg8::gelu_pk(cg);
                res[e] = ge.x * cv.x; res[e + 1] = ge.y * cv.y;
            }
            v4u w; w.x = pk2(res[0], res[1]); w.y = pk2(res[2], res[3]); w.z = pk2(res[4], res[5]); w.w = pk2(res[6], res[7]);
            *(GAS v4u*)(act + m * DFF + j0) = w;
#pragma unroll
            for (int e = 0; e < 8; ++e) { g2[e] = g1[e]; g1[e] = g0[e]; v2[e] = v1[e]; v1[e] = v0[e]; }
        }
    }
}

constexpr int N_PHASES = 13;
struct Args { const float* in[31]; float* out; unsigned char* ws; int ph_lo, ph_hi; };
__global__ void __launch_bounds__(NWAVES * 64, 2) mk_fwd(Args args) {
    extern __shared__ __attribute__((aligned(16))) unsigned char lds[];
    Frame F;
    F.lds = (LAS unsigned char*)lds;
    F.MISC = (volatile LAS unsigned*)(F.lds + MISC_OFF);
    F.wave = __builtin_amdgcn_readfirstlane((int)threadIdx.x >> 6);
    F.G = gridDim.x; { const int bx = blockIdx.x; F.vcu = (F.G % 8 == 0) ? (bx % 8) * (F.G / 8) + bx / 8 : bx; }
    F.out = args.out; F.ws = args.ws;
    F.ctl = (gu32*)(args.ws + WS_CTL);
    for (int u = ((int)threadIdx.x); u < (LDS_BYTES - LDSCTL_OFF) / 4; u += NWAVES * 64) ((LAS unsigned*)(F.lds + LDSCTL_OFF))[u] = 0u;
    __syncthreads();
    const int lo = args.ph_lo, hi = args.ph_hi;
    XcdBarrier bar; bar.bar = (unsigned*)(F.ctl + CW_BAR); bar.x = 0; bar.st = nullptr;
    if (hi - lo > 1) bar = xcd_barrier_post((unsigned*)(F.ctl + CW_BAR), F.MISC + 8);
#ifndef PH_MASK
#define PH_MASK 0xFFFFu
#endif
#define IN(k) (((PH_MASK >> (k)) & 1u) && lo <= (k) && (k) < hi)
#define SEAM(k) do { if (IN(k) && IN((k) + 1)) xcd_barrier(bar); } while (0)
    typedef pg8::StaticOrder SO;
    const int bx = (int)blockIdx.x;
    if (IN(0)) { REP(0) phase_p0(F); SEAM(0); }
    if (IN(1)) {
        pg8::Gemm g{(const bf16*)(F.ws + WS_H0B), (const bf16*)(F.ws + WS_BT1), NTOK, N1, DM, DM, DM}; SO S; S.init(NTOK, N1, F.G, bx);
        EpiIn E{(bf16*)(F.ws + WS_MIX), (bf16*)(F.ws + WS_KB), (bf16*)(F.ws + WS_VT), (bf16*)(F.ws + WS_PRW), (const float*)(F.ws + WS_ROPE), F.out};
        REP(1) pg8::gemm_phase<EpiIn, SO, true, true>(F.lds, g, S, E);
        SEAM(1);
    }
    if (IN(2)) { REP(2) phase_prep_a(F); SEAM(2); }
    if (IN(3)) REP(3) {
        const bf16* al = (const bf16*)(F.ws + WS_ALORA);
        { pg8::Gemm g{al, (const bf16*)(F.ws + WS_BTD), NTOK, 1024, 128, 512, 128}; SO S; S.init(NTOK, 1024, F.G, bx, 128);
          EpiDecay E{(float*)(F.ws + WS_REC), inptr(12)}; pg8::gemm_phase<EpiDecay, SO, true, true>(F.lds, g, S, E); }
        { pg8::Gemm g{al + 128, (const bf16*)(F.ws + WS_BTA), NTOK, 1024, 128, 512, 128}; SO S; S.init(NTOK, 1024, F.G, (bx + 132) % F.G, 128);
          EpiVec<0> E{(bf16*)(F.ws + WS_ASIG), inptr(14)}; pg8::gemm_phase<EpiVec<0>, SO, true, true>(F.lds, g, S, E); }
        { pg8::Gemm g{al + 256, (const bf16*)(F.ws + WS_BTG), NTOK, 1024, 256, 512, 256}; SO S; S.init(NTOK, 1024, F.G, (bx + 8) % F.G, 256);
          EpiVec<1> E{(bf16*)(F.ws + WS_G), nullptr}; pg8::gemm_phase<EpiVec<1>, SO, true, true>(F.lds, g, S, E); }
    }
    SEAM(3);
    if (IN(4)) { REP(4) phase_prep_b(F); SEAM(4); }
    if (IN(5)) { phase_scan(F); SEAM(5); }
    if (IN(6)) { REP(6) phase_post(F); SEAM(6); }
    if (IN(7)) {
        pg8::Gemm g{(const bf16*)(F.ws + WS_MIX), (const bf16*)(F.ws + WS_BT2), NTOK, DM, DM, DM, DM}; { SO S; S.init(NPROMPT, DM, F.G, bx, DM); EpiRes E{F.out + O_Y}; pg8::gemm_phase<EpiRes, SO, true, true>(F.lds, g, S, E); }
        { pg8::SubOrder S; S.init(32, DM, DM, 8, F.G, bx); EpiSlab E{(float*)(F.ws + WS_SLAB)}; pg8::gemm_phase<EpiSlab, pg8::SubOrder, true, true>(F.lds, g, S, E); }
        SEAM(7);
    }
    if (IN(8)) { phase_ln<true>(F, inptr(23), inptr(24), (bf16*)(F.ws + WS_H1B), 8); SEAM(8); }
    if (IN(9)) {
        pg8::Gemm g{(const bf16*)(F.ws + WS_H1B), (const bf16*)(F.ws + WS_BT3), NTOK, NUP, DM, DM, DM}; SO S; S.init(NTOK, NUP, F.G, bx);
        EpiUp E{(bf16*)(F.ws + WS_UP), F.out}; REP(9) pg8::gemm_phase<EpiUp, SO, true, true>(F.lds, g, S, E);
        SEAM(9);
    }
    if (IN(10)) { REP(10) phase_conv(F); SEAM(10); }
    if (IN(11)) {
        pg8::Gemm g{(const bf16*)(F.ws + WS_ACT), (const bf16*)(F.ws + WS_BT4), NTOK, DM, DFF, DFF, DFF}; { SO S; S.init(NPROMPT, DM, F.G, bx, DFF); EpiRes E{F.out + O_Y}; pg8::gemm_phase<EpiRes, SO, true, true>(F.lds, g, S, E); }
        { pg8::SubOrder S; S.init(32, DM, DFF, 11, F.G, bx); EpiSlab E{(float*)(F.ws + WS_SLAB)}; pg8::gemm_phase<EpiSlab, pg8::SubOrder, true, true>(F.lds, g, S, E); }
        SEAM(11);
    }
    if (IN(12)) { phase_ln<false>(F, inptr(29), inptr(30), nullptr, 11); }
#undef IN
#undef SEAM
}

extern "C" void kernel_launch(void* const* d_in, const int* in_sizes, int n_in, void* d_out, int out_size, void* d_ws, size_t ws_size, hipStream_t stream) {
    static int grid = 0;
    if (grid == 0) {
        if (n_in != 31 || ws_size < WS_END) { fprintf(stderr, "kernel_launch: unexpected inputs (n_in %d, ws %zu)\n", n_in, ws_size); grid = -1; return; }
        int dev = 0, cus = 0, per_cu = 0;
        if (hipGetDevice(&dev) != hipSuccess || hipDeviceGetAttribute(&cus, hipDeviceAttributeMultiprocessorCount, dev) != hipSuccess) { grid = -1; return; }
        if (hipFuncSetAttribute((const void*)mk_fwd, hipFuncAttributeMaxDynamicSharedMemorySize, LDS_BYTES) != hipSuccess) { fprintf(stderr, "kernel_launch: hipFuncSetAttribute failed\n"); grid = -1; return; }
        if (hipOccupancyMaxActiveBlocksPerMultiprocessor(&per_cu, (const void*)mk_fwd, NWAVES * 64, LDS_BYTES) != hipSuccess || per_cu < 1) { fprintf(stderr, "kernel_launch: occupancy query says %d\n", per_cu); per_cu = 1; }
        (void)hipGetLastError();
        grid = cus;
    }
    if (grid < 0) return;
    (void)hipMemsetAsync((char*)d_ws + WS_CTL, 0, CTL_ZERO_BYTES, stream);
    Args a{};
    for (int i = 0; i < 31; ++i) a.in[i] = (const float*)d_in[i];
    a.out = (float*)d_out; a.ws = (unsigned char*)d_ws;
#if MK_PER_PHASE
    for (int p = 0; p < N_PHASES; ++p) { a.ph_lo = p; a.ph_hi = p + 1; hipLaunchKernelGGL(mk_fwd, dim3(grid), dim3(NWAVES * 64), LDS_BYTES, stream, a); }
#else
    a.ph_lo = 0; a.ph_hi = N_PHASES;
    hipLaunchKernelGGL(mk_fwd, dim3(grid), dim3(NWAVES * 64), LDS_BYTES, stream, a);
#endif
}
```

Baseline: 1.402 ms.

## Serialize attention and scan phase, stage K/V in LDS per workgroup

Stops overlapping the RWKV scan (waves 0-3) with attention and weight transposes (waves 4-7) in the same phase. Attention now runs first as whole-workgroup units that stage K and transposed V into LDS, and the scan follows with all waves loading while only four compute. The projection epilogue writes V row-major with vector stores instead of scattered transposed stores, and cache K/V conversion moves into the attention unit. The weight transpose gains vectorized loads and runs after the scan. This loses the old intra-phase overlap in exchange for LDS reuse of K/V and simpler synchronization.

```diff
diff --git a/kernel.hip b/kernel.hip
--- a/kernel.hip
+++ b/kernel.hip
@@ -207,20 +207,17 @@
 constexpr size_t WS_BT2 = 1218 * QMiB;
 constexpr size_t WS_MIX = 1250 * QMiB;
 constexpr size_t WS_KB  = 1382 * QMiB;
-constexpr size_t KB_SAMP = (size_t)NPROMPT * 128;
-constexpr size_t WS_VT  = WS_KB + (KB_SAMP + 8 * 160 * 128) * 2;
-constexpr size_t VT_SAMP = (size_t)4 * 128 * 2048;
-constexpr size_t WS_ROPE = WS_VT + (VT_SAMP + 8 * 128 * 160) * 2;
+constexpr size_t WS_VB  = WS_KB + (size_t)NTOK * 128 * 2;
+constexpr size_t WS_ROPE = WS_VB + (size_t)NTOK * 128 * 2;
 constexpr size_t WS_RKR = WS_ROPE + 2048 * 64 * 4;
-constexpr size_t WS_END = WS_RKR + (size_t)NTOK * 16 * 4;
-constexpr size_t WS_BTD = 1214 * QMiB;
+constexpr size_t WS_BTD = WS_RKR + (size_t)NTOK * 16 * 4;
 constexpr size_t WS_BTA = WS_BTD + 1024 * 128 * 2;
 constexpr size_t WS_BTG = WS_BTA + 1024 * 128 * 2;
-static_assert(WS_BTG + 1024 * 256 * 2 <= 1218 * QMiB, "lora weights below bt2");
+constexpr size_t WS_END = WS_BTG + 1024 * 256 * 2;
 static_assert(WS_END <= 352 * MiB, "ws map");
 static_assert(WS_ALORA >= WS_PRW + (size_t)NTOK * PRW_LD * 2, "alora after prw");
 static_assert(WS_ACT + (size_t)NTOK * DFF * 2 <= WS_BT2, "act below bt2");
-static_assert(WS_VCOPY + (size_t)NTOK * 1024 * 2 <= WS_BTD, "vcopy below lora weights");
+static_assert(WS_VCOPY + (size_t)NTOK * 1024 * 2 <= WS_BT2, "vcopy below bt2");
 static_assert(WS_REC + (size_t)NTOK * 16 * 320 * 4 <= WS_G, "rec below g");
 static_assert(WS_UP + (size_t)NTOK * NUP * 2 <= WS_BT3, "up below bt3");
 constexpr int CW_BAR = 4096;
@@ -348,13 +345,16 @@
 template <int MAPMODE>
 __device__ __forceinline__ void transpose_item(const float* W, int K, int N, bf16* WT, LAS float* scr, int item, int lane) {
     const int nblk = N / 32, kb = item / nblk, nb = item % nblk, k0 = 64 * kb, n0 = 32 * nb;
-#pragma unroll 8
-    for (int i = 0; i < 32; ++i) { const int kk = 2 * i + (lane >> 5); scr[kk * 33 + (lane & 31)] = W[(size_t)(k0 + kk) * N + n0 + (lane & 31)]; }
+    f32x4 t[8];
+#pragma unroll
+    for (int i = 0; i < 8; ++i) t[i] = *(const GAS f32x4*)(W + (size_t)(k0 + 8 * i + (lane >> 3)) * N + n0 + 4 * (lane & 7));
+#pragma unroll
+    for (int i = 0; i < 8; ++i) *(LAS f32x4*)(scr + (8 * i + (lane >> 3)) * 36 + 4 * (lane & 7)) = t[i];
     LDS_WAIT(); asm volatile("" ::: "memory");
     const int c = lane & 7;
 #pragma unroll
-    for (int j = 0; j < 4; ++j) { const int n = (lane >> 3) + 8 * j; const LAS float* s = scr + (8 * c) * 33 + n;
-        v4u o; o.x = pk2(s[0 * 33], s[1 * 33]); o.y = pk2(s[2 * 33], s[3 * 33]); o.z = pk2(s[4 * 33], s[5 * 33]); o.w = pk2(s[6 * 33], s[7 * 33]);
+    for (int j = 0; j < 4; ++j) { const int n = (lane >> 3) + 8 * j; const LAS float* s = scr + (8 * c) * 36 + n;
+        v4u o; o.x = pk2(s[0 * 36], s[1 * 36]); o.y = pk2(s[2 * 36], s[3 * 36]); o.z = pk2(s[4 * 36], s[5 * 36]); o.w = pk2(s[6 * 36], s[7 * 36]);
         int row = n0 + n;
         if (MAPMODE == 1) { if (row < 1152) row = (row & ~63) | rho_of_d(row & 63); }
         *(GAS v4u*)(WT + (size_t)row * K + k0 + 8 * c) = o; }
@@ -413,12 +413,19 @@
       for (int i = gt; i < 8 * 96 * 128 / 4; i += NGT) { const int sb = i / (96 * 32), r = i % (96 * 32);
           ((GAS f32x4*)(F.out + O_SK + (size_t)sb * 128 * 128))[r] = ((const GAS f32x4*)(ck + (size_t)sb * 128 * 128 + 32 * 128))[r];
           ((GAS f32x4*)(F.out + O_SV + (size_t)sb * 128 * 128))[r] = ((const GAS f32x4*)(cv + (size_t)sb * 128 * 128 + 32 * 128))[r]; } }
-    { const float* ck = inptr(2); const float* cv = inptr(3); bf16* kb = (bf16*)(F.ws + WS_KB) + KB_SAMP; bf16* vt = (bf16*)(F.ws + WS_VT) + VT_SAMP;
-      for (int i = gt; i < 8 * 128 * 128; i += NGT) { const int sb = i >> 14, key = (i >> 7) & 127, c = i & 127, kvh = c >> 6, d = c & 63;
-          kb[((size_t)sb * 160 + key) * 128 + kvh * 64 + rho_of_d(d)] = (bf16)f2bf(ck[i]);
-          vt[((size_t)sb * 128 + c) * 160 + key] = (bf16)f2bf(cv[i]); } }
     { bf16* h0b = (bf16*)(F.ws + WS_H0B);
       for (int m = gw; m < NTOK; m += NGW) ln_row<true, true>(xrow_ptr(F, m), inptr(7), inptr(8), F.out + O_Y + (size_t)m * DM, h0b + (size_t)m * DM, ((int)threadIdx.x & 63)); }
+}
+
+__device__ __forceinline__ void convert_late(Frame& F) {
+    LAS float* scr = (LAS float*)(F.lds + F.wave * 16384);
+    const int gw = F.vcu * NWAVES + F.wave, NGW = F.G * NWAVES;
+    bf16* bt3 = (bf16*)(F.ws + WS_BT3); bf16* bt4 = (bf16*)(F.ws + WS_BT4);
+    constexpr int I_UP = (DM / 64) * (NUP / 32), I_DN = (DFF / 64) * (DM / 32);
+    for (int it = gw; it < I_UP + I_DN; it += NGW) {
+        if (it < I_UP) transpose_item<0>(inptr(25), DM, NUP, bt3, scr, it, ((int)threadIdx.x & 63));
+        else transpose_item<0>(inptr(28), DFF, DM, bt4, scr, it - I_UP, ((int)threadIdx.x & 63));
+    }
 }
 
 using pg8::Unit;
@@ -447,24 +454,20 @@
             EPI_ROWS_BEGIN
                 const RowInfo ri = rowinfo(row);
                 const int wrow = ri.t - (ri.L - 128);
-                const bool smp = ri.seq >= 4;
-                float* ok = !smp ? out + O_PK + (size_t)ri.seq * 128 * 128 : out + O_SK + (size_t)(ri.seq - 4) * 128 * 128;
-                float* ov = !smp ? out + O_PV + (size_t)ri.seq * 128 * 128 : out + O_SV + (size_t)(ri.seq - 4) * 128 * 128;
+                float* ok = (ri.seq < 4) ? out + O_PK + (size_t)ri.seq * 128 * 128 : out + O_SK + (size_t)(ri.seq - 4) * 128 * 128;
+                float* ov = (ri.seq < 4) ? out + O_PV + (size_t)ri.seq * 128 * 128 : out + O_SV + (size_t)(ri.seq - 4) * 128 * 128;
                 {
                     const f32x4 cs = *(const GAS f32x4*)(rope + ri.pos * 64 + d0), sn = *(const GAS f32x4*)(rope + ri.pos * 64 + 32 + d0);
                     const f32x4 x1 = acc[ai][0][m][0], x2 = acc[ai][0][m][1];
                     const f32x4 o1 = x1 * cs - x2 * sn, o2 = x2 * cs + x1 * sn;
                     v4u w; w.x = pk2(o1.x, o1.y); w.y = pk2(o1.z, o1.w); w.z = pk2(o2.x, o2.y); w.w = pk2(o2.z, o2.w);
-                    bf16* kdst = !smp ? kb + (size_t)row * 128 + cw : kb + KB_SAMP + ((size_t)(ri.seq - 4) * 160 + 128 + ri.t) * 128 + cw;
-                    *(GAS v4u*)kdst = w;
+                    *(GAS v4u*)(kb + (size_t)row * 128 + cw) = w;
                     if (wrow >= 0) { *(GAS f32x4*)(ok + (size_t)wrow * 128 + kvh * 64 + d0) = o1; *(GAS f32x4*)(ok + (size_t)wrow * 128 + kvh * 64 + 32 + d0) = o2; }
                 }
                 {
                     const f32x4 x1 = acc[ai][1][m][0], x2 = acc[ai][1][m][1];
-                    bf16* vdst = !smp ? vb + ((size_t)ri.seq * 128 + cw) * 2048 + ri.t : vb + VT_SAMP + ((size_t)(ri.seq - 4) * 128 + cw) * 160 + 128 + ri.t;
-                    const size_t ldv = !smp ? 2048 : 160;
-                    vdst[0 * ldv] = (bf16)f2bf(x1.x); vdst[1 * ldv] = (bf16)f2bf(x1.y); vdst[2 * ldv] = (bf16)f2bf(x1.z); vdst[3 * ldv] = (bf16)f2bf(x1.w);
-                    vdst[4 * ldv] = (bf16)f2bf(x2.x); vdst[5 * ldv] = (bf16)f2bf(x2.y); vdst[6 * ldv] = (bf16)f2bf(x2.z); vdst[7 * ldv] = (bf16)f2bf(x2.w);
+                    v4u w; w.x = pk2(x1.x, x1.y); w.y = pk2(x1.z, x1.w); w.z = pk2(x2.x, x2.y); w.w = pk2(x2.z, x2.w);
+                    *(GAS v4u*)(vb + (size_t)row * 128 + cw) = w;
                     if (wrow >= 0) { *(GAS f32x4*)(ov + (size_t)wrow * 128 + cw) = x1; *(GAS f32x4*)(ov + (size_t)wrow * 128 + cw + 4) = x2; }
                 }
             EPI_ROWS_END
@@ -648,15 +651,38 @@
     }
 }
 
-__device__ __forceinline__ void attn_item(Frame& F, int item) {
-    const bf16* kb = (const bf16*)(F.ws + WS_KB); const bf16* vt = (const bf16*)(F.ws + WS_VT); bf16* mix = (bf16*)(F.ws + WS_MIX);
-    const int lane = (int)threadIdx.x & 63, r = lane & 31, h = lane >> 5;
-    int row0, nqt, nkt, hq; const bf16* K0; const bf16* V0; int ldv;
-    if (item < 2048) { const int b = item >> 9, n = (item >> 4) & 31; hq = item & 15; row0 = b * 2048 + 64 * n; nqt = 2; const int back = n < 2 ? n : 2; nkt = 2 * (back + 1);
-        K0 = kb + (size_t)(row0 - 64 * back) * 128; V0 = vt + (size_t)b * 128 * 2048 + (64 * (n - back)); ldv = 2048; }
-    else { const int j = item - 2048, sb = j >> 4; hq = j & 15; row0 = NPROMPT + 32 * sb; nqt = 1; nkt = 5; K0 = kb + KB_SAMP + (size_t)sb * 160 * 128; V0 = vt + VT_SAMP + (size_t)sb * 128 * 160; ldv = 160; }
-    const int kvh = hq >> 3;
-    K0 += kvh * 64; V0 += (size_t)kvh * 64 * ldv;
+constexpr int KS_LD = 72, VT_LD = 200;
+constexpr int ATT_KS_OFF = 0, ATT_VT_OFF = 192 * KS_LD * 2;
+__device__ __forceinline__ void attn_unit(Frame& F, int u) {
+    const bf16* kb = (const bf16*)(F.ws + WS_KB); const bf16* vb = (const bf16*)(F.ws + WS_VB); bf16* mix = (bf16*)(F.ws + WS_MIX);
+    LAS bf16* Ks = (LAS bf16*)(F.lds + ATT_KS_OFF); LAS bf16* Vt = (LAS bf16*)(F.lds + ATT_VT_OFF);
+    const int tid = ((int)threadIdx.x), lane = ((int)threadIdx.x & 63), wave = F.wave;
+    int row0, nqt, nkt, kvh, krow0, ncache = 0, sb = 0;
+    if (u < 256) { const int b = u >> 6, n = (u >> 1) & 31; kvh = u & 1; row0 = b * 2048 + 64 * n; nqt = 2; const int back = n < 2 ? n : 2; krow0 = row0 - 64 * back; nkt = 2 * (back + 1); }
+    else { sb = (u - 256) >> 1; kvh = u & 1; row0 = NPROMPT + 32 * sb; nqt = 1; krow0 = row0; nkt = 5; ncache = 128; }
+    const int nkeys = 32 * nkt;
+    __syncthreads();
+    for (int i = tid; i < nkeys * 8; i += 512) {
+        const int key = i >> 3, dg = i & 7;
+        v4u kw, vw;
+        if (key < ncache) {
+            const float* ck = inptr(2) + ((size_t)(sb * 128 + key) * 2 + kvh) * 64; const float* cv = inptr(3) + ((size_t)(sb * 128 + key) * 2 + kvh) * 64;
+            const f32x4 k1 = *(const GAS f32x4*)(ck + 4 * dg), k2 = *(const GAS f32x4*)(ck + 32 + 4 * dg);
+            kw.x = pk2(k1.x, k1.y); kw.y = pk2(k1.z, k1.w); kw.z = pk2(k2.x, k2.y); kw.w = pk2(k2.z, k2.w);
+            const f32x4 v1 = *(const GAS f32x4*)(cv + 8 * dg), v2 = *(const GAS f32x4*)(cv + 8 * dg + 4);
+            vw.x = pk2(v1.x, v1.y); vw.y = pk2(v1.z, v1.w); vw.z = pk2(v2.x, v2.y); vw.w = pk2(v2.z, v2.w);
+        } else {
+            const size_t r = (size_t)(krow0 + key - ncache);
+            kw = *(const GAS v4u*)(kb + r * 128 + kvh * 64 + 8 * dg);
+            vw = *(const GAS v4u*)(vb + r * 128 + kvh * 64 + 8 * dg);
+        }
+        *(LAS v4u*)(Ks + key * KS_LD + 8 * dg) = kw;
+        LAS bf16* vt = Vt + (8 * dg) * VT_LD + key;
+        vt[0 * VT_LD] = (bf16)(vw.x & 0xffffu); vt[1 * VT_LD] = (bf16)(vw.x >> 16); vt[2 * VT_LD] = (bf16)(vw.y & 0xffffu); vt[3 * VT_LD] = (bf16)(vw.y >> 16);
+        vt[4 * VT_LD] = (bf16)(vw.z & 0xffffu); vt[5 * VT_LD] = (bf16)(vw.z >> 16); vt[6 * VT_LD] = (bf16)(vw.w & 0xffffu); vt[7 * VT_LD] = (bf16)(vw.w >> 16);
+    }
+    __syncthreads();
+    const int hq = kvh * 8 + wave, r = lane & 31, h = lane >> 5;
     const float sink = inptr(10)[hq];
     for (int qt = 0; qt < nqt; ++qt) {
         bf16* qrow = mix + (size_t)(row0 + 32 * qt + r) * DM + hq * 64;
@@ -670,7 +696,7 @@
             for (int e = 0; e < 16; ++e) X[kt][e] = 0.f;
             if (kt < nkt) {
 #pragma unroll
-                for (int ds = 0; ds < 4; ++ds) { const bf16x8 kf = *(const GAS bf16x8*)(K0 + (size_t)(32 * kt + r) * 128 + 16 * ds + 8 * h);
+                for (int ds = 0; ds < 4; ++ds) { const bf16x8 kf = *(const LAS bf16x8*)(Ks + (32 * kt + r) * KS_LD + 16 * ds + 8 * h);
                     X[kt] = __builtin_amdgcn_mfma_f32_32x32x16_bf16(kf, qf[ds], X[kt], 0, 0, 0); }
             }
         }
@@ -700,8 +726,8 @@
                 const bf16x8 pb = __builtin_bit_cast(bf16x8, pw);
 #pragma unroll
                 for (int dt = 0; dt < 2; ++dt) {
-                    const bf16* vp = V0 + (size_t)(32 * dt + r) * ldv + 32 * kt + 16 * s + 4 * h;
-                    const v2u a0 = *(const GAS v2u*)(vp), a1 = *(const GAS v2u*)(vp + 8);
+                    const LAS bf16* vp = Vt + (32 * dt + r) * VT_LD + 32 * kt + 16 * s + 4 * h;
+                    const v2u a0 = *(const LAS v2u*)(vp), a1 = *(const LAS v2u*)(vp + 8);
                     v4u aw; aw.x = a0.x; aw.y = a0.y; aw.z = a1.x; aw.w = a1.y;
                     O[dt] = __builtin_amdgcn_mfma_f32_32x32x16_bf16(__builtin_bit_cast(bf16x8, aw), pb, O[dt], 0, 0, 0);
                 }
@@ -718,41 +744,32 @@
 }
 
 constexpr int SC_BUF = 32 * 5 * 64 * 4 + 32 * 16 * 4;
-constexpr int HELP_OFF = 90112, HELP_STRIDE = 8704;
-__device__ __forceinline__ void grp_barrier(volatile LAS unsigned* cnt, unsigned& epoch) {
-    epoch += 4u;
-    asm volatile("s_waitcnt vmcnt(0) lgkmcnt(0)" ::: "memory");
-    if (((int)threadIdx.x & 63) == 0) __hip_atomic_fetch_add((LAS unsigned*)cnt, 1u, __ATOMIC_RELAXED, __HIP_MEMORY_SCOPE_WORKGROUP);
-    for (unsigned sp = 0; (int)(*cnt - epoch) < 0 && sp < (1u << 24); ++sp) __builtin_amdgcn_s_sleep(1);
-    asm volatile("" ::: "memory");
-}
-__device__ __forceinline__ void scan_job(Frame& F, int m0, int T, int hh, int q, const float* s_in, float* s_out, unsigned& epoch) {
+__device__ __forceinline__ void scan_job(Frame& F, int m0, int T, int hh, int q, const float* s_in, float* s_out) {
     const float* rec = (const float*)(F.ws + WS_REC); const bf16* vcopy = (const bf16*)(F.ws + WS_VCOPY); float* og = (float*)(F.ws + WS_O);
-    volatile LAS unsigned* cnt = F.MISC + 16;
-    const int tid = (int)threadIdx.x & 255, lane = tid & 63, wave = F.wave;
-    const int st = tid >> 3, p8 = tid & 7;
+    const int tid = ((int)threadIdx.x), lane = ((int)threadIdx.x & 63), wave = F.wave;
+    const int st = tid >> 4, part = tid & 15;
     const int nch = T / 32;
-    f32x4 rg[5][2]; float vr[2];
-#define SC_LOAD(c_) do { const size_t m_ = (size_t)(m0 + 32 * (c_) + st); const float* rp_ = rec + (m_ * 16 + hh) * 320 + p8 * 4; \
-        _Pragma("unroll") for (int k = 0; k < 5; ++k) { rg[k][0] = *(const GAS f32x4*)(rp_ + k * 64); rg[k][1] = *(const GAS f32x4*)(rp_ + k * 64 + 32); } \
-        vr[0] = __builtin_bit_cast(float, (unsigned)vcopy[m_ * 1024 + hh * 64 + 16 * q + p8] << 16); vr[1] = __builtin_bit_cast(float, (unsigned)vcopy[m_ * 1024 + hh * 64 + 16 * q + p8 + 8] << 16); } while (0)
+    f32x4 rg[5]; float vr;
+#define SC_LOAD(c_) do { const size_t m_ = (size_t)(m0 + 32 * (c_) + st); const float* rp_ = rec + (m_ * 16 + hh) * 320 + part * 4; \
+        _Pragma("unroll") for (int k = 0; k < 5; ++k) rg[k] = *(const GAS f32x4*)(rp_ + k * 64); \
+        vr = __builtin_bit_cast(float, (unsigned)vcopy[m_ * 1024 + hh * 64 + 16 * q + part] << 16); } while (0)
 #define SC_WRITE(b_) do { LAS float* buf_ = (LAS float*)(F.lds + (b_) * SC_BUF); \
-        _Pragma("unroll") for (int k = 0; k < 5; ++k) { *(LAS f32x4*)(buf_ + (st * 5 + k) * 64 + p8 * 4) = rg[k][0]; *(LAS f32x4*)(buf_ + (st * 5 + k) * 64 + p8 * 4 + 32) = rg[k][1]; } \
-        buf_[32 * 320 + st * 16 + p8] = vr[0]; buf_[32 * 320 + st * 16 + p8 + 8] = vr[1]; } while (0)
-    const int rgp = lane >> 4, cl = lane & 15, irow = 16 * q + 4 * wave + rgp, j0 = 4 * cl;
+        _Pragma("unroll") for (int k = 0; k < 5; ++k) *(LAS f32x4*)(buf_ + (st * 5 + k) * 64 + part * 4) = rg[k]; \
+        buf_[32 * 320 + st * 16 + part] = vr; } while (0)
+    const int rgp = lane >> 4, cl = lane & 15, irow = 16 * q + 4 * (wave & 3) + rgp, j0 = 4 * cl;
     f32x4 S = (f32x4){0.f, 0.f, 0.f, 0.f};
-    if (s_in) S = *(const GAS f32x4*)(s_in + (size_t)irow * 64 + j0);
-    grp_barrier(cnt, epoch);
+    if (s_in && wave < 4) S = *(const GAS f32x4*)(s_in + (size_t)irow * 64 + j0);
+    __syncthreads();
     SC_LOAD(0); SC_WRITE(0);
     if (nch > 1) SC_LOAD(1);
     for (int c = 0; c < nch; ++c) {
-        grp_barrier(cnt, epoch);
+        __syncthreads();
         if (c + 1 < nch) SC_WRITE((c + 1) & 1);
         if (c + 2 < nch) SC_LOAD(c + 2);
-        {
+        if (wave < 4) {
             const LAS float* buf = (const LAS float*)(F.lds + (c & 1) * SC_BUF);
             const LAS float* bp = buf + j0;
-            const LAS float* vp = buf + 32 * 320 + 4 * wave + rgp;
+            const LAS float* vp = buf + 32 * 320 + 4 * (wave & 3) + rgp;
             float* op = og + (size_t)(m0 + 32 * c + cl) * 1024 + hh * 64 + irow;
             f32x4 A = *(const LAS f32x4*)(bp), R = *(const LAS f32x4*)(bp + 64), W = *(const LAS f32x4*)(bp + 128), B = *(const LAS f32x4*)(bp + 192), Kv = *(const LAS f32x4*)(bp + 256);
             float v = vp[0], ov = 0.f, pprev = 0.f;
@@ -776,35 +793,21 @@
             S = (f32x4){S01.x, S01.y, S23.x, S23.y};
         }
     }
-    *(GAS f32x4*)(s_out + (size_t)irow * 64 + j0) = S;
-#undef SC_LOAD
-#undef SC_WRITE
+    if (wave < 4) *(GAS f32x4*)(s_out + (size_t)irow * 64 + j0) = S;
 }
 
 __device__ __forceinline__ void phase_scan(Frame& F) {
-    if (F.wave < 4) {
-        unsigned epoch = 0u;
-        __builtin_amdgcn_s_setprio(3);
-        REP(5) for (int j = F.vcu; j < 256; j += F.G) {
-            const int chain = j >> 2, q = j & 3, b = chain >> 4, hh = chain & 15;
-            scan_job(F, b * 2048, 2048, hh, q, nullptr, F.out + O_PWKV + ((size_t)(b * 16 + hh)) * 4096, epoch);
-        }
-        for (int j = F.vcu; j < 512; j += F.G) {
-            const int chain = j >> 2, q = j & 3, sb = chain >> 4, hh = chain & 15;
-            scan_job(F, NPROMPT + 32 * sb, 32, hh, q, inptr(4) + ((size_t)(sb * 16 + hh)) * 4096, F.out + O_SWKV + ((size_t)(sb * 16 + hh)) * 4096, epoch);
-        }
-        __builtin_amdgcn_s_setprio(0);
-    } else {
-        const int hw = F.wave - 4, ghw = F.vcu * 4 + hw, NH = F.G * 4;
-        for (int it = ghw; it < 2048 + 128; it += NH) attn_item(F, it);
-        LAS float* scr = (LAS float*)(F.lds + HELP_OFF + hw * HELP_STRIDE);
-        bf16* bt3 = (bf16*)(F.ws + WS_BT3); bf16* bt4 = (bf16*)(F.ws + WS_BT4);
-        constexpr int I_UP = (DM / 64) * (NUP / 32), I_DN = (DFF / 64) * (DM / 32);
-        REP(13) for (int it = ghw; it < I_UP + I_DN; it += NH) {
-            if (it < I_UP) transpose_item<0>(inptr(25), DM, NUP, bt3, scr, it, (int)threadIdx.x & 63);
-            else transpose_item<0>(inptr(28), DFF, DM, bt4, scr, it - I_UP, (int)threadIdx.x & 63);
-        }
-    }
+    for (int u = F.vcu; u < 272; u += F.G) attn_unit(F, u);
+    REP(5) for (int j = F.vcu; j < 256; j += F.G) {
+        const int chain = j >> 2, q = j & 3, b = chain >> 4, hh = chain & 15;
+        scan_job(F, b * 2048, 2048, hh, q, nullptr, F.out + O_PWKV + ((size_t)(b * 16 + hh)) * 4096);
+    }
+    for (int j = F.vcu; j < 512; j += F.G) {
+        const int chain = j >> 2, q = j & 3, sb = chain >> 4, hh = chain & 15;
+        scan_job(F, NPROMPT + 32 * sb, 32, hh, q, inptr(4) + ((size_t)(sb * 16 + hh)) * 4096, F.out + O_SWKV + ((size_t)(sb * 16 + hh)) * 4096);
+    }
+    __syncthreads();
+    REP(13) convert_late(F);
 }
 
 __device__ __forceinline__ void phase_post(Frame& F) {
@@ -920,7 +923,7 @@
     if (IN(0)) { REP(0) phase_p0(F); SEAM(0); }
     if (IN(1)) {
         pg8::Gemm g{(const bf16*)(F.ws + WS_H0B), (const bf16*)(F.ws + WS_BT1), NTOK, N1, DM, DM, DM}; SO S; S.init(NTOK, N1, F.G, bx);
-        EpiIn E{(bf16*)(F.ws + WS_MIX), (bf16*)(F.ws + WS_KB), (bf16*)(F.ws + WS_VT), (bf16*)(F.ws + WS_PRW), (const float*)(F.ws + WS_ROPE), F.out};
+        EpiIn E{(bf16*)(F.ws + WS_MIX), (bf16*)(F.ws + WS_KB), (bf16*)(F.ws + WS_VB), (bf16*)(F.ws + WS_PRW), (const float*)(F.ws + WS_ROPE), F.out};
         REP(1) pg8::gemm_phase<EpiIn, SO, true, true>(F.lds, g, S, E);
         SEAM(1);
     }
```

Result: no change. 1.384 ms (-1.2%).
